# Optimization experiments

Measured on AMD Instinct MI355X. Metric: run time of the kernel, lower is better.

The kernel has to match this reference:

```python
"""Two-layer hybrid decoder trunk (YOCO-style dual path): RG-LRU (Hawk) layer(s) first, then MoBA block-sparse attention layer(s) that all read ONE shared K/V computed from the residual stream after the last RG-LRU layer.

Input  x: (BATCH, SEQ, D_MODEL) float32.
Output y: (BATCH, SEQ, D_MODEL) residual stream after DEPTH layers.

Layer A (Hawk recurrent block): pre-RMSNorm -> combined input projection D -> [x-branch D_RNN | gate D_RNN];
  x-branch: width-4 causal depthwise conv -> RG-LRU (block-diagonal gates, associative scan over positions);
  output = RG-LRU(...) * silu(gate) -> output projection -> residual add.
Shared K/V (computed once): RMSNorm -> K/V projection -> per-head RMS k-norm -> rotary on k -> blocks of 256 + block means.
Layer B (MoBA): pre-RMSNorm -> combined input projection D -> [q (H*Dh) | gate D_ATTN]; q-norm + rotary;
  each query scores fully-past key blocks by q . mean(k), keeps top min(3, #past) plus its own block (causal inside),
  attends over the gathered blocks; output * silu(gate) -> output projection -> residual add.
"""
import jax, jax.numpy as jnp
from jax import lax

D_MODEL = 1024
BATCH = 2
SEQ = 16384
DEPTH = 2

N_A_LAYERS = max(1, DEPTH // 2)
N_B_LAYERS = DEPTH - N_A_LAYERS

D_RNN = D_MODEL
N_RG_BLOCKS = 8
RG_BW = D_RNN // N_RG_BLOCKS
CONV_WIDTH = 4
RG_C = 8.0

N_HEADS = 8
HEAD_DIM = 128
D_ATTN = N_HEADS * HEAD_DIM
MOBA_BLOCK = 256
MOBA_TOPK = 3
Q_CHUNK = 64
ROPE_THETA = 10000.0
EPS = 1e-6
NEG_INF = -1e30


def rms_norm(x, g):
    xf = x.astype(jnp.float32)
    y = xf * lax.rsqrt(jnp.mean(xf * xf, axis=-1, keepdims=True) + EPS)
    return (y * g.astype(jnp.float32)).astype(x.dtype)


def rope(x, pos):
    half = HEAD_DIM // 2
    inv = ROPE_THETA ** (-jnp.arange(half, dtype=jnp.float32) / half)
    ang = pos.astype(jnp.float32)[:, None] * inv[None, :]
    cos = jnp.cos(ang)[None, :, None, :]
    sin = jnp.sin(ang)[None, :, None, :]
    xf = x.astype(jnp.float32)
    x1, x2 = xf[..., :half], xf[..., half:]
    return jnp.concatenate([x1 * cos - x2 * sin, x2 * cos + x1 * sin], axis=-1).astype(x.dtype)


def causal_depthwise_conv(x, w, b):
    S = x.shape[1]
    xp = jnp.pad(x, ((0, 0), (CONV_WIDTH - 1, 0), (0, 0)))
    y = xp[:, 0:S] * w[0]
    for k in range(1, CONV_WIDTH):
        y = y + xp[:, k:k + S] * w[k]
    return y + b


def block_diag_linear(x, w, b):
    B, S, _ = x.shape
    xb = x.reshape(B, S, N_RG_BLOCKS, RG_BW)
    y = jnp.einsum('bsni,nij->bsnj', xb, w).reshape(B, S, D_RNN)
    return y + b


def rg_lru(x, r_w, r_b, i_w, i_b, lam):
    r = jax.nn.sigmoid(block_diag_linear(x, r_w, r_b).astype(jnp.float32))
    i = jax.nn.sigmoid(block_diag_linear(x, i_w, i_b).astype(jnp.float32))
    log_a = -RG_C * r * jax.nn.softplus(-lam.astype(jnp.float32))
    a = jnp.exp(log_a)
    mult = jnp.sqrt(-jnp.expm1(2.0 * log_a))
    bterm = mult * (i * x.astype(jnp.float32))

    def combine(left, right):
        a_l, b_l = left
        a_r, b_r = right
        return a_l * a_r, a_r * b_l + b_r

    _, h = lax.associative_scan(combine, (a, bterm), axis=1)
    return h.astype(x.dtype)


def hawk_layer(x, norm_g, in_w, conv_w, conv_b, r_w, r_b, i_w, i_b, lam, out_w):
    h = rms_norm(x, norm_g)
    u = h @ in_w
    xb, gate = u[..., :D_RNN], u[..., D_RNN:]
    xb = causal_depthwise_conv(xb, conv_w, conv_b)
    y = rg_lru(xb, r_w, r_b, i_w, i_b, lam) * jax.nn.silu(gate)
    return x + y @ out_w


def shared_kv(x, kv_norm_g, kv_w, k_norm_g, pos):
    B, S, _ = x.shape
    h = rms_norm(x, kv_norm_g)
    kv = (h @ kv_w).reshape(B, S, 2, N_HEADS, HEAD_DIM)
    k = rope(rms_norm(kv[:, :, 0], k_norm_g), pos)
    v = kv[:, :, 1]
    nb = -(-S // MOBA_BLOCK)
    pad = nb * MOBA_BLOCK - S
    k = jnp.pad(k, ((0, 0), (0, pad), (0, 0), (0, 0)))
    v = jnp.pad(v, ((0, 0), (0, pad), (0, 0), (0, 0)))
    kb = k.reshape(B, nb, MOBA_BLOCK, N_HEADS, HEAD_DIM).transpose(0, 3, 1, 2, 4)
    vb = v.reshape(B, nb, MOBA_BLOCK, N_HEADS, HEAD_DIM).transpose(0, 3, 1, 2, 4)
    kmean = jnp.mean(kb.astype(jnp.float32), axis=3)
    return kb, vb, kmean


def moba_attention(q, kb, vb, kmean):
    B, S, H, Dh = q.shape
    nb = kb.shape[2]
    topk = min(MOBA_TOPK, nb)
    qh = jnp.transpose(q, (0, 2, 1, 3))
    scale = HEAD_DIM ** -0.5
    blk_ids = jnp.arange(nb)
    gather_blocks = jax.vmap(jax.vmap(lambda t, idx: t[idx]))

    def chunk(c):
        q0 = c * Q_CHUNK
        qc = lax.dynamic_slice_in_dim(qh, q0, Q_CHUNK, axis=2)
        qpos = q0 + jnp.arange(Q_CHUNK)
        own = q0 // MOBA_BLOCK
        g = jnp.einsum('bhqd,bhnd->bhqn', qc.astype(jnp.float32), kmean)
        g = jnp.where(blk_ids < own, g, -jnp.inf)
        _, sel = lax.top_k(g, topk)
        valid = sel < own
        k_sel = gather_blocks(kb, sel)
        v_sel = gather_blocks(vb, sel)
        s_sel = jnp.einsum('bhqd,bhqkld->bhqkl', qc, k_sel).astype(jnp.float32) * scale
        s_sel = jnp.where(valid[..., None], s_sel, NEG_INF)
        k_own = lax.dynamic_index_in_dim(kb, own, axis=2, keepdims=False)
        v_own = lax.dynamic_index_in_dim(vb, own, axis=2, keepdims=False)
        s_own = jnp.einsum('bhqd,bhld->bhql', qc, k_own).astype(jnp.float32) * scale
        kpos = own * MOBA_BLOCK + jnp.arange(MOBA_BLOCK)
        s_own = jnp.where(kpos[None, :] <= qpos[:, None], s_own, NEG_INF)
        s = jnp.concatenate([s_sel.reshape(B, H, Q_CHUNK, topk * MOBA_BLOCK), s_own], axis=-1)
        p = jax.nn.softmax(s, axis=-1).astype(q.dtype)
        p_sel = p[..., :topk * MOBA_BLOCK].reshape(B, H, Q_CHUNK, topk, MOBA_BLOCK)
        p_own = p[..., topk * MOBA_BLOCK:]
        return (jnp.einsum('bhqkl,bhqkld->bhqd', p_sel, v_sel)
                + jnp.einsum('bhql,bhld->bhqd', p_own, v_own))

    o = lax.map(chunk, jnp.arange(S // Q_CHUNK))
    return jnp.transpose(o, (1, 0, 3, 2, 4)).reshape(B, S, H * Dh)


def moba_layer(x, norm_g, in_w, q_norm_g, out_w, kb, vb, kmean, pos):
    B, S, _ = x.shape
    h = rms_norm(x, norm_g)
    u = h @ in_w
    q = u[..., :D_ATTN].reshape(B, S, N_HEADS, HEAD_DIM)
    gate = u[..., D_ATTN:]
    q = rope(rms_norm(q, q_norm_g), pos)
    o = moba_attention(q, kb, vb, kmean) * jax.nn.silu(gate)
    return x + o @ out_w


def setup_inputs(seed: int = 0) -> dict:
    key = jax.random.key(seed)
    ks = jax.random.split(key, 24)
    f32 = jnp.float32
    nA, nB = N_A_LAYERS, N_B_LAYERS

    def nrm(k, shape, scale):
        return jax.random.normal(k, shape, f32) * scale

    x = jax.random.normal(ks[0], (BATCH, SEQ, D_MODEL), f32)
    a_norm = 1.0 + nrm(ks[1], (nA, D_MODEL), 0.02)
    a_in_w = nrm(ks[2], (nA, D_MODEL, 2 * D_RNN), D_MODEL ** -0.5)
    a_conv_w = nrm(ks[3], (nA, CONV_WIDTH, D_RNN), CONV_WIDTH ** -0.5)
    a_conv_b = nrm(ks[4], (nA, D_RNN), 0.02)
    a_r_w = nrm(ks[5], (nA, N_RG_BLOCKS, RG_BW, RG_BW), RG_BW ** -0.5)
    a_r_b = nrm(ks[6], (nA, D_RNN), 0.02)
    a_i_w = nrm(ks[7], (nA, N_RG_BLOCKS, RG_BW, RG_BW), RG_BW ** -0.5)
    a_i_b = nrm(ks[8], (nA, D_RNN), 0.02)
    a_c = jax.random.uniform(ks[9], (nA, D_RNN), f32, 0.9, 0.999)
    a_base = a_c ** (1.0 / RG_C)
    a_lambda = jnp.log(a_base) - jnp.log1p(-a_base)
    a_out_w = nrm(ks[10], (nA, D_RNN, D_MODEL), D_RNN ** -0.5)
    kv_norm = 1.0 + nrm(ks[11], (D_MODEL,), 0.02)
    kv_w = nrm(ks[12], (D_MODEL, 2 * D_ATTN), D_MODEL ** -0.5)
    k_norm = 1.0 + nrm(ks[13], (HEAD_DIM,), 0.02)
    b_norm = 1.0 + nrm(ks[14], (nB, D_MODEL), 0.02)
    b_in_w = nrm(ks[15], (nB, D_MODEL, 2 * D_ATTN), D_MODEL ** -0.5)
    q_norm = 1.0 + nrm(ks[16], (nB, HEAD_DIM), 0.02)
    b_out_w = nrm(ks[17], (nB, D_ATTN, D_MODEL), D_ATTN ** -0.5)
    return {"x": x, "a_norm": a_norm, "a_in_w": a_in_w, "a_conv_w": a_conv_w, "a_conv_b": a_conv_b,
            "a_r_w": a_r_w, "a_r_b": a_r_b, "a_i_w": a_i_w, "a_i_b": a_i_b, "a_lambda": a_lambda,
            "a_out_w": a_out_w, "kv_norm": kv_norm, "kv_w": kv_w, "k_norm": k_norm,
            "b_norm": b_norm, "b_in_w": b_in_w, "q_norm": q_norm, "b_out_w": b_out_w}


def reference(x, a_norm, a_in_w, a_conv_w, a_conv_b, a_r_w, a_r_b, a_i_w, a_i_b, a_lambda,
              a_out_w, kv_norm, kv_w, k_norm, b_norm, b_in_w, q_norm, b_out_w):
    S = x.shape[1]
    pos = jnp.arange(S, dtype=jnp.int32)
    for l in range(N_A_LAYERS):
        x = hawk_layer(x, a_norm[l], a_in_w[l], a_conv_w[l], a_conv_b[l], a_r_w[l], a_r_b[l],
                       a_i_w[l], a_i_b[l], a_lambda[l], a_out_w[l])
    kb, vb, kmean = shared_kv(x, kv_norm, kv_w, k_norm, pos)
    for j in range(N_B_LAYERS):
        x = moba_layer(x, b_norm[j], b_in_w[j], q_norm[j], b_out_w[j], kb, vb, kmean, pos)
    return x
```

## Files before the change

kernel.hip:

```cpp
#include <hip/hip_runtime.h>
#include <cstdio>
#include <cstdint>

#ifndef MK_N_LAUNCHES
#define MK_N_LAUNCHES 1
#endif
#ifndef MK_PHMASK
#define MK_PHMASK 0x7ff
#endif
#ifndef MK_LAST_PHASE
#define MK_LAST_PHASE 10
#endif

namespace pg8 {
#define PG8_LAS __attribute__((address_space(3)))
typedef unsigned short bf16_t;
typedef short bf16x8 __attribute__((ext_vector_type(8)));
typedef float f32x4 __attribute__((ext_vector_type(4)));
typedef unsigned u32x4 __attribute__((ext_vector_type(4)));
typedef unsigned u32x2 __attribute__((ext_vector_type(2)));
constexpr int BM = 256, BK = 64, HALF = 128, HTB = HALF * BK * 2, STAGE_BYTES = 8 * HTB, NXCD = 8, WGM = 8;

__host__ __device__ __forceinline__ int lds_byte(int r, int c) { const int st = (r >> 4) * 2 + (c >> 5), rr = r & 15, cc = c & 31, ob = rr * 64 + cc * 2; return st * 1024 + (ob ^ (((ob >> 9) & 1) << 5)); }
__host__ __device__ __forceinline__ void stage_rc(int b, int& R, int& C) { const int st = b / 1024, sb = b % 1024, swz = sb ^ (((sb >> 9) & 1) << 5); R = (st >> 1) * 16 + swz / 64; C = (st & 1) * 32 + (swz % 64) / 2; }
__host__ __device__ __forceinline__ int perm32(int rho) { const int n = rho >> 4, i = rho & 15; return 8 * (i >> 2) + 4 * n + (i & 3); }

struct Unit { int pm, pn; };
struct Gemm { const bf16_t* A; const bf16_t* Bt; int M, N, K; };

struct StaticOrder {
    int nM, nN, nwg, G, c;
    __host__ __device__ void init(int M, int N, int G_, int c_) { nM = M / BM; nN = N / BM; nwg = nM * nN; G = G_; c = c_; }
    __host__ __device__ bool next(int i, Unit& u) const {
        const long L = (long)i * G + c; if (L >= nwg) return false;
        int wgid = (int)L; { const int q = nwg / NXCD, r = nwg % NXCD, xcd = wgid % NXCD, off = wgid / NXCD; wgid = (xcd < r ? xcd * (q + 1) : r * (q + 1) + (xcd - r) * q) + off; }
        const int nig = WGM * nN, gid = wgid / nig, fm = gid * WGM, gsz = (nM - fm) < WGM ? (nM - fm) : WGM;
        u.pm = fm + ((wgid % nig) % gsz); u.pn = (wgid % nig) / gsz; return true;
    }
    __device__ __forceinline__ void a_ready(const Unit&) const {}
    __device__ __forceinline__ void done(const Unit&) const {}
};

__device__ __forceinline__ unsigned cvt_pk_bf16(float lo, float hi) { unsigned r; asm volatile("v_cvt_pk_bf16_f32 %0, %1, %2" : "=v"(r) : "v"(lo), "v"(hi)); return r; }

template <class Epi, class Sched, bool ALIGN_EPI = false, bool SP2 = false>
__device__ __forceinline__ void gemm_phase(PG8_LAS unsigned char* lds, const Gemm g, const Sched& S, const Epi& E) {
    const int tid = threadIdx.x, wid = __builtin_amdgcn_readfirstlane(tid >> 6), lane = tid & 63, wr = wid >> 2, wc = wid & 3, fr = lane & 15, fq = lane >> 4;
    const int K = g.K, nt = K / BK;
    unsigned voffA[2], voffB[2];
#pragma unroll
    for (int i = 0; i < 2; ++i) { int R, C; stage_rc(tid * 16 + i * 8192, R, C); const int Rb = Epi::PERM ? ((R & ~31) + perm32(R & 31)) : R;
        voffA[i] = (unsigned)(R * K + C) * 2u; voffB[i] = (unsigned)(Rb * K + C) * 2u; }
    const size_t kstep = (size_t)(BK * 2);
    const size_t hstep = (size_t)HALF * K * 2;
    const size_t tstep = 2 * hstep;
    const unsigned ldsw = (unsigned)wid * 1024u;
    const int aoff = lds_byte(wr * 64 + fr, fq * 8), boff = lds_byte(wc * 32 + fr, fq * 8);
#define PG8_SA(b, h) (((b) * 2 + (h)) * HTB)
#define PG8_SB(b, h) ((4 + (b) * 2 + (h)) * HTB)
#define PG8_STAGE(bufoff, gbase, voff) do { _Pragma("unroll") for (int _i = 0; _i < 2; ++_i) \
        __builtin_amdgcn_global_load_lds((const unsigned*)((const char*)(gbase) + (voff)[_i]), (PG8_LAS unsigned*)(lds + (bufoff) + ldsw + _i * 8192), 16, 0, 0); } while (0)
#define PG8_LDA(dst, b, h) do { _Pragma("unroll") for (int m = 0; m < 4; ++m) _Pragma("unroll") for (int k = 0; k < 2; ++k) dst[m][k] = *(const PG8_LAS bf16x8*)(lds + PG8_SA(b, h) + aoff + m * 2048 + k * 1024); } while (0)
#define PG8_LDB(dst, b, h) do { _Pragma("unroll") for (int n = 0; n < 2; ++n) _Pragma("unroll") for (int k = 0; k < 2; ++k) dst[n][k] = *(const PG8_LAS bf16x8*)(lds + PG8_SB(b, h) + boff + n * 2048 + k * 1024); } while (0)
#define PG8_MMA(ai, bj, At, Bt) do { __builtin_amdgcn_s_setprio(1); _Pragma("unroll") for (int m = 0; m < 4; ++m) _Pragma("unroll") for (int n = 0; n < 2; ++n) _Pragma("unroll") for (int k = 0; k < 2; ++k) \
        acc[ai][bj][m][n] = __builtin_amdgcn_mfma_f32_16x16x32_bf16(Bt[n][k], At[m][k], acc[ai][bj][m][n], 0, 0, 0); __builtin_amdgcn_s_setprio(0); } while (0)
#define PG8_WAIT_V(n) asm volatile("s_waitcnt vmcnt(" #n ")" ::: "memory")
#define PG8_WAIT_L(n) asm volatile("s_waitcnt lgkmcnt(" #n ")" ::: "memory")
#define PG8_BAR __builtin_amdgcn_s_barrier()
#define PG8_SCHED __builtin_amdgcn_sched_barrier(0)
    Unit cur, nxt; int ui = 0;
    if (!S.next(0, cur)) return;
    f32x4 acc[2][2][4][2];
#pragma unroll
    for (int a = 0; a < 2; ++a)
#pragma unroll
        for (int b = 0; b < 2; ++b)
#pragma unroll
            for (int m = 0; m < 4; ++m)
#pragma unroll
                for (int n = 0; n < 2; ++n) acc[a][b][m][n] = (f32x4){0.f, 0.f, 0.f, 0.f};
    bf16x8 At[4][2], B0[2][2], B1[2][2];
    const char* cA = (const char*)g.A + (size_t)cur.pm * tstep; const char* cB = (const char*)g.Bt + (size_t)cur.pn * tstep;
    S.a_ready(cur);
    if constexpr (SP2) {
        PG8_STAGE(PG8_SB(0, 0), cB, voffB); PG8_STAGE(PG8_SB(0, 1), cB + hstep, voffB); PG8_STAGE(PG8_SA(0, 0), cA, voffA); PG8_STAGE(PG8_SA(0, 1), cA + hstep, voffA);
        if (wr == 1) PG8_BAR;
        PG8_WAIT_V(2); PG8_BAR;
        PG8_STAGE(PG8_SB(1, 0), cB + kstep, voffB); PG8_STAGE(PG8_SA(1, 0), cA + kstep, voffA); PG8_STAGE(PG8_SB(1, 1), cB + hstep + kstep, voffB);
        PG8_WAIT_V(6); PG8_BAR;
    } else {
        PG8_STAGE(PG8_SB(0, 0), cB, voffB); PG8_STAGE(PG8_SA(0, 0), cA, voffA); PG8_STAGE(PG8_SB(0, 1), cB + hstep, voffB); PG8_STAGE(PG8_SA(0, 1), cA + hstep, voffA);
        if (wr == 1) PG8_BAR;
        PG8_WAIT_V(4); PG8_BAR;
        PG8_STAGE(PG8_SB(1, 0), cB + kstep, voffB); PG8_STAGE(PG8_SA(1, 0), cA + kstep, voffA); PG8_STAGE(PG8_SB(1, 1), cB + hstep + kstep, voffB);
        PG8_WAIT_V(6); PG8_BAR;
    }
    for (;;) {
        const bool has_next = S.next(ui + 1, nxt);
        const char* nA = has_next ? (const char*)g.A + (size_t)nxt.pm * tstep : cA; const char* nB = has_next ? (const char*)g.Bt + (size_t)nxt.pn * tstep : cB;
        for (int t = 0; t < nt; t += 2) {
            const bool last = (t == nt - 2);
            const char* a1 = cA + (size_t)(t + 1) * kstep;
            const char* a2 = last ? nA : cA + (size_t)(t + 2) * kstep; const char* b2 = last ? nB : cB + (size_t)(t + 2) * kstep;
            const char* a3 = a2 + kstep; const char* b3 = b2 + kstep;
            if (last && has_next) S.a_ready(nxt);
            if constexpr (SP2) {
            PG8_LDB(B0, 0, 0); PG8_LDB(B1, 0, 1); PG8_SCHED; PG8_LDA(At, 0, 0); PG8_STAGE(PG8_SA(1, 1), a1 + hstep, voffA);
            PG8_WAIT_V(8); PG8_WAIT_L(0); PG8_BAR; PG8_MMA(0, 0, At, B0); PG8_MMA(0, 1, At, B1); PG8_BAR; PG8_SCHED;
            PG8_LDA(At, 0, 1); PG8_STAGE(PG8_SB(0, 0), b2, voffB); PG8_STAGE(PG8_SB(0, 1), b2 + hstep, voffB); PG8_STAGE(PG8_SA(0, 0), a2, voffA);
            PG8_WAIT_V(8); PG8_WAIT_L(0); PG8_BAR; PG8_MMA(1, 0, At, B0); PG8_MMA(1, 1, At, B1); PG8_BAR; PG8_SCHED;
            PG8_LDB(B0, 1, 0); PG8_LDB(B1, 1, 1); PG8_SCHED; PG8_LDA(At, 1, 0); PG8_STAGE(PG8_SA(0, 1), a2 + hstep, voffA);
            PG8_WAIT_V(8); PG8_WAIT_L(0); PG8_BAR; PG8_MMA(0, 0, At, B0); PG8_MMA(0, 1, At, B1); PG8_BAR; PG8_SCHED;
            PG8_LDA(At, 1, 1); PG8_STAGE(PG8_SB(1, 0), b3, voffB); PG8_STAGE(PG8_SB(1, 1), b3 + hstep, voffB); PG8_STAGE(PG8_SA(1, 0), a3, voffA);
            PG8_WAIT_V(8); PG8_WAIT_L(0); PG8_BAR; PG8_MMA(1, 0, At, B0); PG8_MMA(1, 1, At, B1); PG8_BAR; PG8_SCHED;
            } else {
            PG8_LDB(B0, 0, 0); PG8_SCHED; PG8_LDA(At, 0, 0); PG8_STAGE(PG8_SA(1, 1), a1 + hstep, voffA);
            PG8_WAIT_L(8); PG8_BAR; PG8_WAIT_L(0); PG8_MMA(0, 0, At, B0); PG8_BAR; PG8_SCHED;
            PG8_LDB(B1, 0, 1); PG8_STAGE(PG8_SB(0, 0), b2, voffB);
            PG8_BAR; PG8_WAIT_L(0); PG8_MMA(0, 1, At, B1); PG8_BAR;
            PG8_LDA(At, 0, 1); PG8_STAGE(PG8_SA(0, 0), a2, voffA);
            PG8_BAR; PG8_WAIT_L(0); PG8_MMA(1, 0, At, B0); PG8_BAR; PG8_SCHED;
            PG8_STAGE(PG8_SB(0, 1), b2 + hstep, voffB);
            PG8_WAIT_V(6); PG8_BAR; PG8_MMA(1, 1, At, B1); PG8_BAR;
            PG8_LDB(B0, 1, 0); PG8_SCHED; PG8_LDA(At, 1, 0); PG8_STAGE(PG8_SA(0, 1), a2 + hstep, voffA);
            PG8_WAIT_L(8); PG8_BAR; PG8_WAIT_L(0); PG8_MMA(0, 0, At, B0); PG8_BAR; PG8_SCHED;
            PG8_LDB(B1, 1, 1); PG8_STAGE(PG8_SB(1, 0), b3, voffB);
            PG8_BAR; PG8_WAIT_L(0); PG8_MMA(0, 1, At, B1); PG8_BAR;
            PG8_LDA(At, 1, 1); PG8_STAGE(PG8_SA(1, 0), a3, voffA);
            PG8_BAR; PG8_WAIT_L(0); PG8_MMA(1, 0, At, B0); PG8_BAR; PG8_SCHED;
            PG8_STAGE(PG8_SB(1, 1), b3 + hstep, voffB);
            PG8_WAIT_V(6); PG8_BAR; PG8_MMA(1, 1, At, B1); PG8_BAR;
            }
        }
        if constexpr (ALIGN_EPI) { if (wr == 0) PG8_BAR; }
        E(acc, cur, wr, wc, fr, fq); S.done(cur);
        if (!has_next) break;
#pragma unroll
        for (int a = 0; a < 2; ++a)
#pragma unroll
            for (int b = 0; b < 2; ++b)
#pragma unroll
                for (int m = 0; m < 4; ++m)
#pragma unroll
                    for (int n = 0; n < 2; ++n) acc[a][b][m][n] = (f32x4){0.f, 0.f, 0.f, 0.f};
        cur = nxt; cA = nA; cB = nB; ++ui;
        if constexpr (ALIGN_EPI) { if (wr == 1) PG8_BAR; }
    }
    PG8_WAIT_V(0);
    if constexpr (!ALIGN_EPI) { if (wr == 0) PG8_BAR; }
    PG8_BAR;
#undef PG8_SA
#undef PG8_SB
#undef PG8_STAGE
#undef PG8_LDA
#undef PG8_LDB
#undef PG8_MMA
#undef PG8_WAIT_V
#undef PG8_WAIT_L
#undef PG8_BAR
#undef PG8_SCHED
}
}

constexpr int NBATCH = 2, SEQ = 16384, T = NBATCH * SEQ, DM = 1024, NH = 8, HD = 128, NBLK = 64, BLK = 256;
constexpr float EPS = 1e-6f;
constexpr float QSCALE = 0.088388347648318440f * 1.4426950408889634f;

constexpr size_t MiB = 1u << 20;
constexpr size_t WS_CTL = 0, CTL_ZERO_BYTES = 1 * MiB;
constexpr size_t WS_WAIN = 2 * MiB, WS_WAOUT = 6 * MiB, WS_WB1 = 8 * MiB, WS_WBOUT = 16 * MiB, WS_WRG = 18 * MiB;
constexpr size_t WS_RS0 = 19 * MiB;
constexpr size_t WS_SSQ1 = 20 * MiB;
constexpr size_t WS_ROPE = 22 * MiB;
constexpr size_t WS_SUMA = 30 * MiB, WS_SUMB = 30 * MiB + 512 * 1024;
constexpr size_t WS_KMEAN = 31 * MiB;
constexpr size_t WS_ENT = 32 * MiB;
constexpr size_t WS_OFFS = 34 * MiB;
constexpr size_t WS_LSE = 36 * MiB;
constexpr size_t SLOT = 64 * MiB;
constexpr size_t WS_S0 = 1 * SLOT;
constexpr size_t WS_S1 = 2 * SLOT;
constexpr size_t WS_S2 = 3 * SLOT;
constexpr size_t WS_S3 = 4 * SLOT;
constexpr size_t WS_S6 = 7 * SLOT;
constexpr size_t WS_END = 8 * SLOT;
constexpr int OFFS_PITCH = 72;
constexpr int CW_BAR = 4096;
constexpr int CW_NTOT = 16384;

constexpr int LDS_BYTES = 163840;
constexpr int MISC_OFF = LDS_BYTES - 256;

#define GAS __attribute__((address_space(1)))
#define LAS __attribute__((address_space(3)))
typedef unsigned short bf16;
typedef unsigned v4u __attribute__((ext_vector_type(4)));
typedef unsigned v2u __attribute__((ext_vector_type(2)));
typedef float f32x4 __attribute__((ext_vector_type(4)));
typedef float f32x16 __attribute__((ext_vector_type(16)));
typedef short bf16x8 __attribute__((ext_vector_type(8)));
typedef short s16x4 __attribute__((ext_vector_type(4)));
#define LDS_WAIT() asm volatile("s_waitcnt lgkmcnt(0)" ::: "memory")
#define VM_WAIT() asm volatile("s_waitcnt vmcnt(0)" ::: "memory")
#define SBAR() __builtin_amdgcn_sched_barrier(0)

__device__ __forceinline__ unsigned f2bf(float f) { unsigned u = __builtin_bit_cast(unsigned, f); return (u + 0x7fffu + ((u >> 16) & 1u)) >> 16; }
__device__ __forceinline__ unsigned pk2(float lo, float hi) { return pg8::cvt_pk_bf16(lo, hi); }
__device__ __forceinline__ float bflo(unsigned w) { return __builtin_bit_cast(float, w << 16); }
__device__ __forceinline__ float bfhi(unsigned w) { return __builtin_bit_cast(float, w & 0xffff0000u); }
__device__ __forceinline__ float bf1(unsigned short h) { return __builtin_bit_cast(float, ((unsigned)h) << 16); }
__device__ __forceinline__ float fast_exp2(float x) { return __builtin_amdgcn_exp2f(x); }
__device__ __forceinline__ float sigmoidf_(float v) { return __builtin_amdgcn_rcpf(1.f + fast_exp2(-v * 1.4426950408889634f)); }
__device__ __forceinline__ float siluf_(float v) { return v * sigmoidf_(v); }

#define XB_TMO      128
#define XB_XCNT(j)  (256  + 64 * (j))
#define XB_XSUB(j)  (1280 + 64 * (j))
#define XB_XGEN(j)  (2304 + 64 * (j))
#define XB_TOP      3328
#define XB_TOPGEN   3392
#define XCD_BAR_WORDS 3456
#define XB_SPIN_CAP (1u << 20)
__device__ __forceinline__ unsigned xb_ld(unsigned* p)              { return __hip_atomic_load(p, __ATOMIC_RELAXED, __HIP_MEMORY_SCOPE_AGENT); }
__device__ __forceinline__ unsigned xb_add(unsigned* p, unsigned v) { return __hip_atomic_fetch_add(p, v, __ATOMIC_RELAXED, __HIP_MEMORY_SCOPE_AGENT); }
__device__ __forceinline__ unsigned xb_xcc_id() { return (unsigned)__builtin_amdgcn_s_getreg((3 << 11) | 20) & 0xFu; }
#define XB_SPIN(cond, bar) do { unsigned _sp = 0; while (cond) { __builtin_amdgcn_s_sleep(1); \
    if ((++_sp & 255u) == 0u) { if (xb_ld(&(bar)[XB_TMO])) break; if (_sp > XB_SPIN_CAP) { atomicAdd(&(bar)[XB_TMO], 1u); break; } } } } while (0)
struct XcdBarrier { unsigned* bar; unsigned x; volatile LAS unsigned* st; };
__device__ __forceinline__ XcdBarrier xcd_barrier_post(unsigned* bar, volatile LAS unsigned* st) {
    XcdBarrier b; b.bar = bar; b.x = xb_xcc_id(); b.st = st;
    if (threadIdx.x == 0) (void)xb_add(&bar[XB_XCNT(b.x)], 1u);
    return b;
}
__device__ __forceinline__ void xcd_barrier_complete(unsigned* bar, unsigned x, unsigned& nloc, unsigned& nx) {
    const unsigned G = gridDim.x * gridDim.y * gridDim.z;
    unsigned sum, cnt, mine, sp = 0u;
    for (;;) {
        sum = 0u; cnt = 0u; mine = 0u;
#pragma unroll
        for (unsigned j = 0; j < 16; ++j) { const unsigned c = xb_ld(&bar[XB_XCNT(j)]); sum += c; cnt += (c > 0u) ? 1u : 0u; mine = (j == x) ? c : mine; }
        if (sum == G) break;
        __builtin_amdgcn_s_sleep(1);
        if ((++sp & 255u) == 0u) { if (xb_ld(&bar[XB_TMO])) break; if (sp > XB_SPIN_CAP) { atomicAdd(&bar[XB_TMO], 1u); break; } }
    }
    nloc = mine > 0u ? mine : 1u; nx = cnt > 0u ? cnt : 1u;
}
__device__ __forceinline__ void xcd_barrier(const XcdBarrier& b) {
    asm volatile("s_waitcnt vmcnt(0)" ::: "memory");
    __syncthreads();
    if (threadIdx.x == 0) {
        unsigned* bar = b.bar;
        __builtin_amdgcn_s_waitcnt(0);
        unsigned nloc = b.st[0], nx = b.st[1];
        if (nloc == 0u) { xcd_barrier_complete(bar, b.x, nloc, nx); b.st[0] = nloc; b.st[1] = nx; }
        const unsigned old = xb_add(&bar[XB_XSUB(b.x)], 1u);
        const unsigned gen = old / nloc;
        if (old + 1u == (gen + 1u) * nloc) {
            __builtin_amdgcn_fence(__ATOMIC_RELEASE, "agent");
            asm volatile("s_waitcnt vmcnt(0)" ::: "memory");
            const unsigned og = xb_add(&bar[XB_TOP], 1u);
            const unsigned tg = og / nx;
            if (og + 1u == (tg + 1u) * nx) xb_add(&bar[XB_TOPGEN], 1u);
            else XB_SPIN(xb_ld(&bar[XB_TOPGEN]) == tg, bar);
            __builtin_amdgcn_fence(__ATOMIC_ACQUIRE, "agent");
            xb_add(&bar[XB_XGEN(b.x)], 1u);
            asm volatile("s_waitcnt vmcnt(0)" ::: "memory");
        } else {
            XB_SPIN(xb_ld(&bar[XB_XGEN(b.x)]) == gen, bar);
            __builtin_amdgcn_fence(__ATOMIC_ACQUIRE, "agent");
            asm volatile("s_waitcnt vmcnt(0)" ::: "memory");
        }
    }
    __syncthreads();
}

struct Args { const float* in[18]; float* out; unsigned char* ws; int ph_lo, ph_hi; };
__device__ __forceinline__ const float* inp(int k) {
    const __attribute__((address_space(4))) Args* ap = (const __attribute__((address_space(4))) Args*)__builtin_amdgcn_kernarg_segment_ptr();
    asm volatile("" : "+s"(ap));
    return ap->in[k];
}
struct Frame {
    LAS unsigned char* lds;
    int tid, lane, wave, vcu, G;
    float* out;
    unsigned char* ws;
};
__device__ __forceinline__ float wave_sum(float v) {
#pragma unroll
    for (int o = 1; o < 64; o <<= 1) v += __shfl_xor(v, o);
    return v;
}

namespace pg8 {
struct EpiAll {
    static constexpr bool PERM = true, AFTER_DRAIN = false;
    int mode;
    unsigned char* ws;
    float* xout;
    __device__ __forceinline__ void operator()(const f32x4 (&acc)[2][2][4][2], const Unit& u, int wr, int wc, int fr, int fq) const {
        const int row0 = u.pm * BM + wr * 64 + fr;
        bf16_t* const o0 = (bf16_t*)(ws + (mode == 1 ? WS_S3 : WS_S1)); bf16_t* const o1 = (bf16_t*)(ws + WS_S2); bf16_t* const o2 = (bf16_t*)(ws + WS_S0); bf16_t* const o3 = (bf16_t*)(ws + WS_S6);
        const float* const rs = (const float*)(ws + (mode == 0 ? WS_RS0 : WS_SSQ1)); float* const ssq = (float*)(ws + WS_SSQ1);
        if (mode == 0 || mode == 2) {
            const int tt = u.pn >> 2; const bool act = (mode == 0) ? (tt == 1) : (tt == 3);
            bf16_t* base = tt == 0 ? o0 : (tt == 1 ? o1 : (tt == 2 ? o2 : o3)); const int col0 = (u.pn & 3) * BM + wc * 32 + 8 * fq;
#pragma unroll
            for (int ai = 0; ai < 2; ++ai)
#pragma unroll
                for (int m = 0; m < 4; ++m) { const int row = row0 + ai * HALF + m * 16; float s;
                    if (mode == 0) s = rs[row];
                    else { const f32x4* sp = (const f32x4*)(rs + (size_t)row * 16); const f32x4 s0 = sp[0], s1 = sp[1], s2 = sp[2], s3 = sp[3];
                        const float tot = ((s0[0] + s0[1]) + (s0[2] + s0[3])) + ((s1[0] + s1[1]) + (s1[2] + s1[3])) + ((s2[0] + s2[1]) + (s2[2] + s2[3])) + ((s3[0] + s3[1]) + (s3[2] + s3[3]));
                        s = 1.0f / sqrtf(tot * (1.0f / DM) + EPS); }
                    bf16_t* rowp = base + (size_t)row * DM + col0;
#pragma unroll
                    for (int bj = 0; bj < 2; ++bj) { f32x4 v0 = acc[ai][bj][m][0] * s, v1 = acc[ai][bj][m][1] * s;
                        if (act) {
#pragma unroll
                            for (int j = 0; j < 4; ++j) { v0[j] = siluf_(v0[j]); v1[j] = siluf_(v1[j]); } }
                        u32x4 w; w.x = cvt_pk_bf16(v0[0], v0[1]); w.y = cvt_pk_bf16(v0[2], v0[3]); w.z = cvt_pk_bf16(v1[0], v1[1]); w.w = cvt_pk_bf16(v1[2], v1[3]);
                        *(u32x4*)(rowp + bj * HALF) = w; } }
        } else if (mode == 1) {
            const float* const xin = inp(0);
            const int col0 = u.pn * BM + wc * 32 + 8 * fq;
#pragma unroll
            for (int ai = 0; ai < 2; ++ai)
#pragma unroll
                for (int m = 0; m < 4; ++m) { const int row = row0 + ai * HALF + m * 16; const size_t off = (size_t)row * DM + col0; float ss = 0.f;
#pragma unroll
                    for (int bj = 0; bj < 2; ++bj) { const f32x4 xa = *(const f32x4*)(xin + off + bj * HALF), xb = *(const f32x4*)(xin + off + bj * HALF + 4);
                        const f32x4 v0 = acc[ai][bj][m][0] + xa, v1 = acc[ai][bj][m][1] + xb;
                        *(f32x4*)(xout + off + bj * HALF) = v0; *(f32x4*)(xout + off + bj * HALF + 4) = v1;
                        ss += ((v0[0] * v0[0] + v0[1] * v0[1]) + (v0[2] * v0[2] + v0[3] * v0[3])) + ((v1[0] * v1[0] + v1[1] * v1[1]) + (v1[2] * v1[2] + v1[3] * v1[3]));
                        u32x4 w; w.x = cvt_pk_bf16(v0[0], v0[1]); w.y = cvt_pk_bf16(v0[2], v0[3]); w.z = cvt_pk_bf16(v1[0], v1[1]); w.w = cvt_pk_bf16(v1[2], v1[3]);
                        *(u32x4*)(o0 + off + bj * HALF) = w; }
                    ss += __shfl_xor(ss, 16); ss += __shfl_xor(ss, 32);
                    if (fq == 0) ssq[(size_t)row * 16 + u.pn * 4 + wc] = ss;
                    asm volatile("" ::: "memory"); }
        } else {
            const int col0 = u.pn * BM + wc * 32 + 8 * fq;
#pragma unroll
            for (int ai = 0; ai < 2; ++ai)
#pragma unroll
                for (int m = 0; m < 4; ++m) { const size_t off = (size_t)(row0 + ai * HALF + m * 16) * DM + col0;
#pragma unroll
                    for (int bj = 0; bj < 2; ++bj) { float* p = xout + off + bj * HALF; const f32x4 xa = *(const f32x4*)p, xb = *(const f32x4*)(p + 4);
                        *(f32x4*)p = acc[ai][bj][m][0] + xa; *(f32x4*)(p + 4) = acc[ai][bj][m][1] + xb; }
                    asm volatile("" ::: "memory"); }
        }
    }
};
}

__device__ __forceinline__ int fperm(int p) { return ((p >> 2) & 1) * 64 + (p >> 5) * 16 + ((p >> 3) & 3) * 4 + (p & 3); }
template <int MODE  >
__device__ __forceinline__ void p0_transpose_item(const float* W, int ldw, int Kd, bf16* WT, int drow0, const float* gain, LAS float* scr, int k0, int n0, int lane) {
    const int nn = n0 + (lane & 31);
    const int sc = (MODE == 1 && nn < 1024) ? ((nn & ~127) + fperm(nn & 127)) : nn;
#pragma unroll 8
    for (int i = 0; i < 32; ++i) { const int kk = 2 * i + (lane >> 5); float v = W[(size_t)(k0 + kk) * ldw + sc]; if (gain) v *= gain[k0 + kk]; scr[kk * 33 + (lane & 31)] = v; }
    LDS_WAIT(); asm volatile("" ::: "memory");
    const int c = lane & 7;
#pragma unroll
    for (int j = 0; j < 4; ++j) { const int n = (lane >> 3) + 8 * j; const LAS float* s = scr + (8 * c) * 33 + n;
        v4u o; o.x = pk2(s[0 * 33], s[1 * 33]); o.y = pk2(s[2 * 33], s[3 * 33]); o.z = pk2(s[4 * 33], s[5 * 33]); o.w = pk2(s[6 * 33], s[7 * 33]);
        *(v4u*)(WT + (size_t)(drow0 + n0 + n) * Kd + k0 + 8 * c) = o; }
    LDS_WAIT(); asm volatile("" ::: "memory");
}
__device__ __forceinline__ void sincos_acc(float angf, float& s, float& c) {
    const double a = (double)angf;
    const double k = __builtin_rint(a * 0.63661977236758134308);
    const double y = __builtin_fma(-k, 1.57079632679489661923, a) - k * 6.123233995736766e-17;
    const double y2 = y * y;
    double sp = -1.0 / 1307674368000.0; sp = sp * y2 + 1.0 / 6227020800.0; sp = sp * y2 - 1.0 / 39916800.0; sp = sp * y2 + 1.0 / 362880.0; sp = sp * y2 - 1.0 / 5040.0; sp = sp * y2 + 1.0 / 120.0; sp = sp * y2 - 1.0 / 6.0; sp = sp * y2 + 1.0;
    const double sy = sp * y;
    double cp = 1.0 / 20922789888000.0; cp = cp * y2 - 1.0 / 87178291200.0; cp = cp * y2 + 1.0 / 479001600.0; cp = cp * y2 - 1.0 / 3628800.0; cp = cp * y2 + 1.0 / 40320.0; cp = cp * y2 - 1.0 / 720.0; cp = cp * y2 + 1.0 / 24.0; cp = cp * y2 - 0.5; cp = cp * y2 + 1.0;
    const int q = ((int)k) & 3;
    const double ss = (q == 0) ? sy : (q == 1) ? cp : (q == 2) ? -sy : -cp;
    const double cc = (q == 0) ? cp : (q == 1) ? -sy : (q == 2) ? -cp : sy;
    s = (float)ss; c = (float)cc;
}
__device__ __forceinline__ void p0_prologue(Frame& F) {
    static constexpr float ROPE_INV[64] = {
        1.000000000e+00f, 8.659643531e-01f, 7.498942018e-01f, 6.493816376e-01f, 5.623413324e-01f, 4.869675338e-01f, 4.216965139e-01f, 3.651741147e-01f, 3.162277639e-01f, 2.738419771e-01f, 2.371373773e-01f, 2.053525001e-01f, 1.778279394e-01f, 1.539926529e-01f, 1.333521456e-01f, 1.154781953e-01f,
        1.000000015e-01f, 8.659642935e-02f, 7.498942316e-02f, 6.493816525e-02f, 5.623413250e-02f, 4.869675264e-02f, 4.216964915e-02f, 3.651741147e-02f, 3.162277490e-02f, 2.738419548e-02f, 2.371373773e-02f, 2.053525113e-02f, 1.778279431e-02f, 1.539926510e-02f, 1.333521400e-02f, 1.154781971e-02f,
        9.999999776e-03f, 8.659643121e-03f, 7.498942316e-03f, 6.493816152e-03f, 5.623413250e-03f, 4.869675264e-03f, 4.216964822e-03f, 3.651741194e-03f, 3.162277630e-03f, 2.738419687e-03f, 2.371373819e-03f, 2.053525066e-03f, 1.778279431e-03f, 1.539926510e-03f, 1.333521446e-03f, 1.154782018e-03f,
        1.000000047e-03f, 8.659643354e-04f, 7.498941850e-04f, 6.493816036e-04f, 5.623413017e-04f, 4.869675322e-04f, 4.216965172e-04f, 3.651741135e-04f, 3.162277571e-04f, 2.738419571e-04f, 2.371373703e-04f, 2.053525095e-04f, 1.778279402e-04f, 1.539926598e-04f, 1.333521504e-04f, 1.154782003e-04f};
    LAS float* scr = (LAS float*)(F.lds + F.wave * 16384);
    const int gw = F.vcu * 8 + F.wave, NGW = F.G * 8;
    bf16* WAIN = (bf16*)(F.ws + WS_WAIN); bf16* WAOUT = (bf16*)(F.ws + WS_WAOUT); bf16* WB1 = (bf16*)(F.ws + WS_WB1); bf16* WBOUT = (bf16*)(F.ws + WS_WBOUT); bf16* WRG = (bf16*)(F.ws + WS_WRG);
    constexpr int I0 = 16 * 64, I1 = 16 * 32, I2 = 16 * 64, I3 = 16 * 64, I4 = 16 * 32, I5 = 16 * 8;
    constexpr int NITEMS = I0 + I1 + I2 + I3 + I4 + I5;
    for (int it = gw; it < NITEMS; it += NGW) {
        int r = it;
        if (r < I0) { p0_transpose_item<0>(inp(2), 2048, DM, WAIN, 0, inp(1), scr, (r / 64) * 64, (r % 64) * 32, F.lane); continue; } r -= I0;
        if (r < I1) { p0_transpose_item<0>(inp(10), 1024, DM, WAOUT, 0, nullptr, scr, (r / 32) * 64, (r % 32) * 32, F.lane); continue; } r -= I1;
        if (r < I2) { p0_transpose_item<1>(inp(12), 2048, DM, WB1, 0, inp(11), scr, (r / 64) * 64, (r % 64) * 32, F.lane); continue; } r -= I2;
        if (r < I3) { p0_transpose_item<1>(inp(15), 2048, DM, WB1, 2048, inp(14), scr, (r / 64) * 64, (r % 64) * 32, F.lane); continue; } r -= I3;
        if (r < I4) { p0_transpose_item<0>(inp(17), 1024, DM, WBOUT, 0, nullptr, scr, (r / 32) * 64, (r % 32) * 32, F.lane); continue; } r -= I4;
        { const int mat = r >> 3, sub = r & 7, n = mat >> 1, which = mat & 1;
          const float* W = (which ? inp(7) : inp(5)) + (size_t)n * 128 * 128;
          p0_transpose_item<0>(W, 128, 128, WRG, n * 256 + which * 128, nullptr, scr, (sub >> 2) * 64, (sub & 3) * 32, F.lane); }
    }
    bf16* XB = (bf16*)(F.ws + WS_S0); float* RS0 = (float*)(F.ws + WS_RS0);
    for (int m = gw; m < T; m += NGW) {
        const f32x4* xr = (const f32x4*)(inp(0) + (size_t)m * DM) + F.lane;
        f32x4 v[4]; float s = 0.f;
#pragma unroll
        for (int j = 0; j < 4; ++j) { v[j] = xr[64 * j]; s += (v[j][0] * v[j][0] + v[j][1] * v[j][1]) + (v[j][2] * v[j][2] + v[j][3] * v[j][3]); }
        s = wave_sum(s);
        if (F.lane == 0) RS0[m] = 1.0f / sqrtf(s * (1.0f / DM) + EPS);
        v2u* o8 = (v2u*)(XB + (size_t)m * DM) + F.lane;
#pragma unroll
        for (int j = 0; j < 4; ++j) { v2u w; w.x = pk2(v[j][0], v[j][1]); w.y = pk2(v[j][2], v[j][3]); o8[64 * j] = w; }
    }
    float* RC = (float*)(F.ws + WS_ROPE); float* RSn = RC + (size_t)SEQ * 64;
    for (int idx = gw * 64 + F.lane; idx < SEQ * 64; idx += NGW * 64) {
        const int pos = idx >> 6, i = idx & 63;
        const float inv = ROPE_INV[i];
        const float ang = (float)pos * inv; float s, c; sincos_acc(ang, s, c);
        RC[idx] = c; RSn[idx] = s;
    }
}

constexpr int XB_PITCH = 272;
constexpr int XB_TILE = 256 * XB_PITCH;
__device__ __forceinline__ void scan_unit(Frame& F, const bool PASS2, int b, int c, int n) {
    LAS unsigned char* XBt = F.lds; LAS unsigned char* SGt = F.lds + XB_TILE;
    const bf16* UX = (const bf16*)(F.ws + WS_S1); const bf16* SG = (const bf16*)(F.ws + WS_S2); bf16* Y = (bf16*)(F.ws + WS_S0);
    float* SUMA = (float*)(F.ws + WS_SUMA); float* SUMB = (float*)(F.ws + WS_SUMB);
    const int t0 = c * BLK; const size_t rowbase = (size_t)b * SEQ + t0;
    {
        const int cg = F.tid & 15, tr = F.tid >> 4, chb = n * 128 + cg * 8;
        float w[4][8], bia[8];
#pragma unroll
        for (int k = 0; k < 4; ++k) { const f32x4 a = *(const f32x4*)(inp(3) + k * DM + chb), bb = *(const f32x4*)(inp(3) + k * DM + chb + 4);
            w[k][0] = a[0]; w[k][1] = a[1]; w[k][2] = a[2]; w[k][3] = a[3]; w[k][4] = bb[0]; w[k][5] = bb[1]; w[k][6] = bb[2]; w[k][7] = bb[3]; }
        { const f32x4 a = *(const f32x4*)(inp(4) + chb), bb = *(const f32x4*)(inp(4) + chb + 4); bia[0] = a[0]; bia[1] = a[1]; bia[2] = a[2]; bia[3] = a[3]; bia[4] = bb[0]; bia[5] = bb[1]; bia[6] = bb[2]; bia[7] = bb[3]; }
        v4u raw[11];
#pragma unroll
        for (int i = 0; i < 11; ++i) { const int t = 8 * tr + i - 3; const bool ok = (c > 0) || (t >= 0);
            raw[i] = ok ? *(const v4u*)(UX + (size_t)((long)rowbase + t) * DM + chb) : (v4u){0u, 0u, 0u, 0u}; }
#pragma unroll
        for (int i = 0; i < 8; ++i) { float o[8];
#pragma unroll
            for (int e = 0; e < 8; ++e) o[e] = bia[e];
#pragma unroll
            for (int k = 0; k < 4; ++k) { const v4u r = raw[i + k];
                o[0] += w[k][0] * bflo(r.x); o[1] += w[k][1] * bfhi(r.x); o[2] += w[k][2] * bflo(r.y); o[3] += w[k][3] * bfhi(r.y);
                o[4] += w[k][4] * bflo(r.z); o[5] += w[k][5] * bfhi(r.z); o[6] += w[k][6] * bflo(r.w); o[7] += w[k][7] * bfhi(r.w); }
            v4u pk; pk.x = pk2(o[0], o[1]); pk.y = pk2(o[2], o[3]); pk.z = pk2(o[4], o[5]); pk.w = pk2(o[6], o[7]);
            *(LAS v4u*)(XBt + (8 * tr + i) * XB_PITCH + cg * 16) = pk; }
    }
    if (PASS2) {
#pragma unroll
        for (int it = 0; it < 8; ++it) { const int id = F.tid + 512 * it, row = id >> 4, ch = id & 15;
            const v4u v = *(const v4u*)(SG + (rowbase + row) * DM + n * 128 + ch * 8);
            *(LAS v4u*)(SGt + row * XB_PITCH + ch * 16) = v; }
    }
    __syncthreads();
    {
        const int w = F.wave, cl = F.lane & 15, q = F.lane >> 4;
        const bf16* WRG = (const bf16*)(F.ws + WS_WRG);
        bf16x8 Br[4], Bi[4];
#pragma unroll
        for (int ks = 0; ks < 4; ++ks) { Br[ks] = *(const bf16x8*)(WRG + (size_t)(n * 256 + 16 * w + cl) * 128 + 32 * ks + 8 * q);
                                         Bi[ks] = *(const bf16x8*)(WRG + (size_t)(n * 256 + 128 + 16 * w + cl) * 128 + 32 * ks + 8 * q); }
        const int ch = n * 128 + 16 * w + cl;
        const float rb = inp(6)[ch], ib = inp(8)[ch], lam = inp(9)[ch];
        const float z = -lam; const float sp = fmaxf(z, 0.f) + log1pf(expf(-fabsf(z)));
        const float c8 = -8.0f * sp;
        float Arun = 1.f, Brun = 0.f, h = 0.f;
        if (PASS2) {
            for (int cc = 0; cc < c; ++cc) { const float A = SUMA[(size_t)(b * 64 + cc) * DM + ch], Bv = SUMB[(size_t)(b * 64 + cc) * DM + ch]; h = A * h + Bv; }
        }
        for (int mt = 0; mt < 16; ++mt) {
            pg8::f32x4 accR = {0.f, 0.f, 0.f, 0.f}, accI = {0.f, 0.f, 0.f, 0.f};
#pragma unroll
            for (int ks = 0; ks < 4; ++ks) { const bf16x8 a = *(const LAS bf16x8*)(XBt + (16 * mt + cl) * XB_PITCH + (32 * ks + 8 * q) * 2);
                accR = __builtin_amdgcn_mfma_f32_16x16x32_bf16(a, Br[ks], accR, 0, 0, 0);
                accI = __builtin_amdgcn_mfma_f32_16x16x32_bf16(a, Bi[ks], accI, 0, 0, 0); }
            float av[4], bv[4]; float Ac = 1.f, Bc = 0.f;
#pragma unroll
            for (int r = 0; r < 4; ++r) { const int tok = 16 * mt + 4 * q + r;
                const float xv = bf1(*(const LAS unsigned short*)(XBt + tok * XB_PITCH + (16 * w + cl) * 2));
                const float rg = sigmoidf_(accR[r] + rb), ig = sigmoidf_(accI[r] + ib);
                const float la = c8 * rg; const float a = fast_exp2(la * 1.4426950408889634f);
                const float x2 = 2.f * la;
                float em1;
                if (x2 > -0.3f) { float pz = 1.0f / 720.0f; pz = pz * x2 + 1.0f / 120.0f; pz = pz * x2 + 1.0f / 24.0f; pz = pz * x2 + 1.0f / 6.0f; pz = pz * x2 + 0.5f; pz = pz * x2 + 1.0f; em1 = -x2 * pz; }
                else em1 = 1.0f - a * a;
                const float mult = sqrtf(em1);
                av[r] = a; bv[r] = mult * ig * xv;
                Bc = a * Bc + bv[r]; Ac *= a; }
            float Ak[4], Bk[4];
#pragma unroll
            for (int k = 0; k < 4; ++k) { Ak[k] = __shfl(Ac, cl + 16 * k); Bk[k] = __shfl(Bc, cl + 16 * k); }
            if (!PASS2) {
#pragma unroll
                for (int k = 0; k < 4; ++k) { Brun = Ak[k] * Brun + Bk[k]; Arun *= Ak[k]; }
            } else {
                float hq = h;
#pragma unroll
                for (int k = 0; k < 3; ++k) if (k < q) hq = Ak[k] * hq + Bk[k];
#pragma unroll
                for (int r = 0; r < 4; ++r) { const int tok = 16 * mt + 4 * q + r; hq = av[r] * hq + bv[r];
                    LAS unsigned short* sp2 = (LAS unsigned short*)(SGt + tok * XB_PITCH + (16 * w + cl) * 2);
                    const float g = bf1(*sp2); *sp2 = (unsigned short)f2bf(hq * g); }
#pragma unroll
                for (int k = 0; k < 4; ++k) h = Ak[k] * h + Bk[k];
            }
        }
        if (!PASS2) { if (q == 0) { SUMA[(size_t)(b * 64 + c) * DM + ch] = Arun; SUMB[(size_t)(b * 64 + c) * DM + ch] = Brun; } }
    }
    __syncthreads();
    if (PASS2) {
#pragma unroll
        for (int it = 0; it < 8; ++it) { const int id = F.tid + 512 * it, row = id >> 4, ch = id & 15;
            const v4u v = *(const LAS v4u*)(SGt + row * XB_PITCH + ch * 16);
            *(v4u*)(Y + (rowbase + row) * DM + n * 128 + ch * 8) = v; }
        __syncthreads();
    }
}

__device__ __forceinline__ void fix_unit(Frame& F, int b, int blk, int h, int which  ) {
    bf16* BUF = (bf16*)(F.ws + (which ? WS_S0 : WS_S1));
    const float* G = which ? inp(16) : inp(13);
    const float* RC = (const float*)(F.ws + WS_ROPE); const float* RSn = RC + (size_t)SEQ * 64;
    LAS float* red = (LAS float*)F.lds;
    const int k16 = F.tid & 15, ts = F.tid >> 4;
    float g[8];
    { const f32x4 a = *(const f32x4*)(G + 4 * k16), bb = *(const f32x4*)(G + 64 + 4 * k16); g[0] = a[0]; g[1] = a[1]; g[2] = a[2]; g[3] = a[3]; g[4] = bb[0]; g[5] = bb[1]; g[6] = bb[2]; g[7] = bb[3]; }
    const float osc = which ? QSCALE : 1.0f;
    float km[8] = {0.f, 0.f, 0.f, 0.f, 0.f, 0.f, 0.f, 0.f};
#pragma unroll 2
    for (int it = 0; it < 8; ++it) {
        const int tl = ts + 32 * it, pos = blk * BLK + tl; const size_t row = (size_t)b * SEQ + pos;
        bf16* p = BUF + row * DM + h * 128 + 8 * k16;
        const v4u raw = *(const v4u*)p;
        float v[8] = {bflo(raw.x), bfhi(raw.x), bflo(raw.y), bfhi(raw.y), bflo(raw.z), bfhi(raw.z), bflo(raw.w), bfhi(raw.w)};
        float ss = 0.f;
#pragma unroll
        for (int e = 0; e < 8; ++e) ss += v[e] * v[e];
        ss += __shfl_xor(ss, 1); ss += __shfl_xor(ss, 2); ss += __shfl_xor(ss, 4); ss += __shfl_xor(ss, 8);
        const float rinv = 1.0f / sqrtf(ss * (1.0f / HD) + EPS);
        const f32x4 cs = *(const f32x4*)(RC + (size_t)pos * 64 + 4 * k16), sn = *(const f32x4*)(RSn + (size_t)pos * 64 + 4 * k16);
        float o[8];
#pragma unroll
        for (int e = 0; e < 4; ++e) { const float x1 = v[e] * rinv * g[e], x2 = v[4 + e] * rinv * g[4 + e];
            o[e] = (x1 * cs[e] - x2 * sn[e]) * osc; o[4 + e] = (x2 * cs[e] + x1 * sn[e]) * osc; }
#pragma unroll
        for (int e = 0; e < 8; ++e) km[e] += o[e];
        v4u w; w.x = pk2(o[0], o[1]); w.y = pk2(o[2], o[3]); w.z = pk2(o[4], o[5]); w.w = pk2(o[6], o[7]);
        *(v4u*)p = w;
    }
    if (which == 0) {
#pragma unroll
        for (int e = 0; e < 8; ++e) red[ts * 128 + 8 * k16 + e] = km[e];
        __syncthreads();
        if (F.tid < 128) { float s = 0.f;
#pragma unroll 8
            for (int j = 0; j < 32; ++j) s += red[j * 128 + F.tid];
            ((float*)(F.ws + WS_KMEAN))[((size_t)(b * NH + h) * NBLK + blk) * HD + F.tid] = s * (1.0f / BLK); }
        __syncthreads();
    }
}

#define KSWZ(row, colB) ((row) * 256 + ((colB) ^ (((row) & 7) << 4)))
__device__ __forceinline__ int crow(int r, int hi) { return (r & 3) + 8 * (r >> 2) + 4 * hi; }
__device__ __forceinline__ int v_st(int k, int c) { const int kk = (k & ~0xC) | ((k & 4) << 1) | ((k & 8) >> 1); return ((kk >> 3) * 4 + (c >> 5)) * 512 + ((kk & 7) * 32 + (c & 31)) * 2; }
__device__ __forceinline__ int v_rd_base(int lane) { return ((lane & 3) << 3) | (((lane >> 2) & 3) << 6) | (((lane >> 4) & 1) << 5) | (((lane >> 5) & 1) << 8); }
constexpr int v_rd_off(int d0, int ks, int half) { return d0 * 512 + ks * 4096 + half * 2048; }
template <int OFF> __device__ __forceinline__ s16x4 tr_read(int vb) {
    s16x4 r; asm volatile("ds_read_b64_tr_b16 %0, %1 offset:%2" : "=&v"(r) : "v"(vb), "i"(OFF) : "memory"); return r;
}
__device__ __forceinline__ void qkt_acc(f32x16& p0, f32x16& p1, const LAS unsigned char* Ks, const bf16x8 (&qr)[8], int r32, int hi) {
#pragma unroll
    for (int d0 = 0; d0 < 8; ++d0) { const int cb = (d0 * 16 + hi * 8) * 2;
        const bf16x8 b0 = *(const LAS bf16x8*)(Ks + KSWZ(r32, cb));
        const bf16x8 b1 = *(const LAS bf16x8*)(Ks + KSWZ(32 + r32, cb));
        p0 = __builtin_amdgcn_mfma_f32_32x32x16_bf16(b0, qr[d0], p0, 0, 0, 0);
        p1 = __builtin_amdgcn_mfma_f32_32x32x16_bf16(b1, qr[d0], p1, 0, 0, 0); }
}
template <int D0> __device__ __forceinline__ void pv_one(f32x16& od, int vb, bf16x8 pa0, bf16x8 pa1, bf16x8 pa2, bf16x8 pa3) {
    const s16x4 l0 = tr_read<v_rd_off(D0, 0, 0)>(vb), h0 = tr_read<v_rd_off(D0, 0, 1)>(vb), l1 = tr_read<v_rd_off(D0, 1, 0)>(vb), h1 = tr_read<v_rd_off(D0, 1, 1)>(vb);
    const s16x4 l2 = tr_read<v_rd_off(D0, 2, 0)>(vb), h2 = tr_read<v_rd_off(D0, 2, 1)>(vb), l3 = tr_read<v_rd_off(D0, 3, 0)>(vb), h3 = tr_read<v_rd_off(D0, 3, 1)>(vb);
    asm volatile("s_waitcnt lgkmcnt(0)" ::: "memory"); SBAR();
#define PKV(L, H) (bf16x8){L[0], L[1], L[2], L[3], H[0], H[1], H[2], H[3]}
    od = __builtin_amdgcn_mfma_f32_32x32x16_bf16(PKV(l0, h0), pa0, od, 0, 0, 0);
    od = __builtin_amdgcn_mfma_f32_32x32x16_bf16(PKV(l1, h1), pa1, od, 0, 0, 0);
    od = __builtin_amdgcn_mfma_f32_32x32x16_bf16(PKV(l2, h2), pa2, od, 0, 0, 0);
    od = __builtin_amdgcn_mfma_f32_32x32x16_bf16(PKV(l3, h3), pa3, od, 0, 0, 0);
#undef PKV
}
__device__ __forceinline__ void attn_subtile(f32x16 (&o)[4], float& m, float& l, const LAS unsigned char* Ks, int vb, const bf16x8 (&qr)[8], int r32, int hi, bool diag, int kb0, int qidx) {
    f32x16 p0 = {}, p1 = {};
    qkt_acc(p0, p1, Ks, qr, r32, hi);
    if (diag) {
#pragma unroll
        for (int r = 0; r < 16; ++r) { const int kk = kb0 + crow(r, hi); if (kk > qidx) p0[r] = -1e30f; if (kk + 32 > qidx) p1[r] = -1e30f; }
    }
    float pmax = p0[0];
#pragma unroll
    for (int r = 1; r < 16; ++r) pmax = fmaxf(pmax, p0[r]);
#pragma unroll
    for (int r = 0; r < 16; ++r) pmax = fmaxf(pmax, p1[r]);
    { auto rr = __builtin_amdgcn_permlane32_swap(__float_as_uint(pmax), __float_as_uint(pmax), false, false);
      pmax = fmaxf(__uint_as_float(rr[0]), __uint_as_float(rr[1])); }
    const float mn = fmaxf(m, pmax); const float alpha = fast_exp2(m - mn); m = mn;
    float ps = 0.f;
#pragma unroll
    for (int r = 0; r < 16; ++r) { p0[r] = fast_exp2(p0[r] - mn); ps += p0[r]; }
#pragma unroll
    for (int r = 0; r < 16; ++r) { p1[r] = fast_exp2(p1[r] - mn); ps += p1[r]; }
    { auto rr = __builtin_amdgcn_permlane32_swap(__float_as_uint(ps), __float_as_uint(ps), false, false);
      ps = __uint_as_float(rr[0]) + __uint_as_float(rr[1]); }
    l = l * alpha + ps;
    if (!__all(alpha == 1.0f)) {
#pragma unroll
        for (int d = 0; d < 4; ++d)
#pragma unroll
            for (int r = 0; r < 16; ++r) o[d][r] *= alpha;
    }
    bf16x8 pa0, pa1, pa2, pa3;
#define PK4(P, BASE, OUT) do { unsigned a0 = pk2(P[BASE + 0], P[BASE + 1]), a1 = pk2(P[BASE + 2], P[BASE + 3]);   \
    unsigned b0 = pk2(P[BASE + 4], P[BASE + 5]), b1 = pk2(P[BASE + 6], P[BASE + 7]);                              \
    auto r0 = __builtin_amdgcn_permlane32_swap(a0, b0, false, false); auto r1 = __builtin_amdgcn_permlane32_swap(a1, b1, false, false); \
    v4u w = {r0[0], r1[0], r0[1], r1[1]}; OUT = __builtin_bit_cast(bf16x8, w); } while (0)
    PK4(p0, 0, pa0); PK4(p0, 8, pa1); PK4(p1, 0, pa2); PK4(p1, 8, pa3);
#undef PK4
    pv_one<0>(o[0], vb, pa0, pa1, pa2, pa3); pv_one<1>(o[1], vb, pa0, pa1, pa2, pa3); pv_one<2>(o[2], vb, pa0, pa1, pa2, pa3); pv_one<3>(o[3], vb, pa0, pa1, pa2, pa3);
}
__device__ __forceinline__ void row_store_T(unsigned char* rowp, const f32x16 (&o)[4], float sc, int hi, bool pred) {
#pragma unroll
    for (int j = 0; j < 8; ++j) { const int d0 = j >> 1, g0 = (j & 1) * 2;
        unsigned ax = pk2(o[d0][4 * g0 + 0] * sc, o[d0][4 * g0 + 1] * sc), ay = pk2(o[d0][4 * g0 + 2] * sc, o[d0][4 * g0 + 3] * sc);
        unsigned bx = pk2(o[d0][4 * g0 + 4] * sc, o[d0][4 * g0 + 5] * sc), by = pk2(o[d0][4 * g0 + 6] * sc, o[d0][4 * g0 + 7] * sc);
        auto r0 = __builtin_amdgcn_permlane32_swap(ax, bx, false, false); auto r1 = __builtin_amdgcn_permlane32_swap(ay, by, false, false);
        const v4u w = {r0[0], r1[0], r0[1], r1[1]};
        if (pred) *(v4u*)(rowp + 32 * j + 16 * hi) = w; }
}
__device__ __forceinline__ void row_load_T(const unsigned char* rowp, f32x16 (&v)[4], int hi) {
    v4u w[8];
#pragma unroll
    for (int j = 0; j < 8; ++j) w[j] = *(const v4u*)(rowp + 32 * j + 16 * hi);
#pragma unroll
    for (int j = 0; j < 8; ++j) { const int d0 = j >> 1, g0 = (j & 1) * 2;
        auto r0 = __builtin_amdgcn_permlane32_swap(w[j].x, w[j].z, false, false); auto r1 = __builtin_amdgcn_permlane32_swap(w[j].y, w[j].w, false, false);
        const unsigned ax = r0[0], bx = r0[1], ay = r1[0], by = r1[1];
        v[d0][4 * g0 + 0] = bflo(ax); v[d0][4 * g0 + 1] = bfhi(ax); v[d0][4 * g0 + 2] = bflo(ay); v[d0][4 * g0 + 3] = bfhi(ay);
        v[d0][4 * g0 + 4] = bflo(bx); v[d0][4 * g0 + 5] = bfhi(bx); v[d0][4 * g0 + 6] = bflo(by); v[d0][4 * g0 + 7] = bfhi(by); }
}
constexpr int KIMG = 0, VIMG = 65536, ATT_AUX = 131072;
__device__ __forceinline__ void load_kv_block(Frame& F, int b, int h, int j) {
    const bf16* KB = (const bf16*)(F.ws + WS_S1); const bf16* VB = (const bf16*)(F.ws + WS_S2);
    const size_t base = ((size_t)b * SEQ + (size_t)j * BLK) * DM + h * 128;
    v4u kr[8], vr[8];
#pragma unroll
    for (int it = 0; it < 8; ++it) { const int id = F.tid + 512 * it, row = id >> 4, c = id & 15;
        kr[it] = *(const v4u*)(KB + base + (size_t)row * DM + c * 8); vr[it] = *(const v4u*)(VB + base + (size_t)row * DM + c * 8); }
#pragma unroll
    for (int it = 0; it < 8; ++it) { const int id = F.tid + 512 * it, row = id >> 4, c = id & 15;
        *(LAS v4u*)(F.lds + KIMG + (row >> 6) * 16384 + KSWZ(row & 63, c * 16)) = kr[it];
        *(LAS v4u*)(F.lds + VIMG + (row >> 6) * 16384 + v_st(row & 63, c * 8)) = vr[it]; }
}

__device__ __forceinline__ void select_unit(Frame& F, int b, int h, int qb) {
    LAS unsigned char* KH = F.lds; LAS unsigned char* KL = F.lds + 16384;
    LAS int* cnt = (LAS int*)(F.lds + 32768); LAS int* cursor = cnt + 64; LAS int* offs = cnt + 128; LAS unsigned short* ent = (LAS unsigned short*)(F.lds + 32768 + 1024);
    const float* KM = (const float*)(F.ws + WS_KMEAN) + (size_t)(b * NH + h) * NBLK * HD;
    const bf16* QB = (const bf16*)(F.ws + WS_S0);
    unsigned short* ENT = (unsigned short*)(F.ws + WS_ENT) + (size_t)((b * NH + h) * NBLK + qb) * 768;
    unsigned short* OFFS = (unsigned short*)(F.ws + WS_OFFS) + (size_t)((b * NH + h) * NBLK + qb) * OFFS_PITCH;
    unsigned* NTOT = (unsigned*)(F.ws + WS_CTL) + CW_NTOT + (b * NH + h) * NBLK;
#pragma unroll
    for (int it = 0; it < 2; ++it) { const int id = F.tid + 512 * it, row = id >> 4, c = id & 15;
        const f32x4 a = *(const f32x4*)(KM + row * HD + c * 8), bb = *(const f32x4*)(KM + row * HD + c * 8 + 4);
        float v[8] = {a[0], a[1], a[2], a[3], bb[0], bb[1], bb[2], bb[3]}; unsigned hw[8]; float lo[8];
#pragma unroll
        for (int e = 0; e < 8; ++e) { if (row >= qb) v[e] = 0.f; hw[e] = f2bf(v[e]); lo[e] = v[e] - __builtin_bit_cast(float, hw[e] << 16); }
        v4u wh = {hw[0] | (hw[1] << 16), hw[2] | (hw[3] << 16), hw[4] | (hw[5] << 16), hw[6] | (hw[7] << 16)};
        v4u wl = {pk2(lo[0], lo[1]), pk2(lo[2], lo[3]), pk2(lo[4], lo[5]), pk2(lo[6], lo[7])};
        *(LAS v4u*)(KH + KSWZ(row, c * 16)) = wh; *(LAS v4u*)(KL + KSWZ(row, c * 16)) = wl; }
    if (F.tid < 64) cnt[F.tid] = 0;
    __syncthreads();
    const int r32 = F.lane & 31, hi = F.lane >> 5, ql = 32 * F.wave + r32;
    const size_t tok = (size_t)b * SEQ + qb * BLK + ql;
    bf16x8 qr[8];
#pragma unroll
    for (int d0 = 0; d0 < 8; ++d0) qr[d0] = *(const bf16x8*)(QB + tok * DM + h * 128 + d0 * 16 + hi * 8);
    f32x16 p0 = {}, p1 = {};
    qkt_acc(p0, p1, KH, qr, r32, hi); qkt_acc(p0, p1, KL, qr, r32, hi);
    float cv[32]; int ci[32];
#pragma unroll
    for (int r = 0; r < 16; ++r) { const int j0 = crow(r, hi), j1 = 32 + crow(r, hi);
        cv[r] = j0 < qb ? p0[r] : -INFINITY; ci[r] = j0; cv[16 + r] = j1 < qb ? p1[r] : -INFINITY; ci[16 + r] = j1; }
    float tv[3]; int ti[3];
#pragma unroll
    for (int pass = 0; pass < 3; ++pass) { float bv = -INFINITY; int bi = 1000;
#pragma unroll
        for (int r = 0; r < 32; ++r) { const bool excl = (pass > 0 && ci[r] == ti[0]) || (pass > 1 && ci[r] == ti[1]);
            const bool take = !excl && ((cv[r] > bv) || (cv[r] == bv && ci[r] < bi)); bv = take ? cv[r] : bv; bi = take ? ci[r] : bi; }
        tv[pass] = bv; ti[pass] = bi; }
    float mv[6]; int mi[6];
#pragma unroll
    for (int k = 0; k < 3; ++k) { mv[k] = tv[k]; mi[k] = ti[k]; mv[3 + k] = __shfl_xor(tv[k], 32); mi[3 + k] = __shfl_xor(ti[k], 32); }
    int fi[3];
#pragma unroll
    for (int pass = 0; pass < 3; ++pass) { float bv = -INFINITY; int bi = 1000;
#pragma unroll
        for (int r = 0; r < 6; ++r) { const bool excl = (pass > 0 && mi[r] == fi[0]) || (pass > 1 && mi[r] == fi[1]);
            const bool take = !excl && ((mv[r] > bv) || (mv[r] == bv && mi[r] < bi)); bv = take ? mv[r] : bv; bi = take ? mi[r] : bi; }
        fi[pass] = bi; }
    const int i1 = fi[0], i2 = fi[1], i3 = fi[2];
    const int nv = qb < 3 ? qb : 3;
    const int js[3] = {i1, i2, i3};
    if (hi == 0) {
#pragma unroll
        for (int s = 0; s < 3; ++s) if (s < nv) __hip_atomic_fetch_add(&cnt[js[s]], 1, __ATOMIC_RELAXED, __HIP_MEMORY_SCOPE_WORKGROUP);
    }
    __syncthreads();
    if (F.wave == 0) {
        const int c = cnt[F.lane]; int incl = c;
#pragma unroll
        for (int o = 1; o < 64; o <<= 1) { const int t = __shfl_up(incl, o); if (F.lane >= o) incl += t; }
        offs[F.lane + 1] = incl; cursor[F.lane] = incl - c; if (F.lane == 0) offs[0] = 0;
        OFFS[F.lane + 1] = (unsigned short)incl; if (F.lane == 0) OFFS[0] = 0;
        if (F.lane < qb && c > 0) atomicAdd(&NTOT[F.lane], (unsigned)c);
    }
    __syncthreads();
    if (hi == 0) {
#pragma unroll
        for (int s = 0; s < 3; ++s) if (s < nv) { const int idx = __hip_atomic_fetch_add(&cursor[js[s]], 1, __ATOMIC_RELAXED, __HIP_MEMORY_SCOPE_WORKGROUP); ent[idx] = (unsigned short)(ql | (s << 8)); }
    }
    __syncthreads();
    const int tot = offs[64];
    for (int i = F.tid; i < tot; i += 512) ENT[i] = ent[i];
    __syncthreads();
}

__device__ __forceinline__ void gathered_attention(Frame& F) {
    LAS int* PFX = (LAS int*)(F.lds + ATT_AUX); LAS int* NT = PFX + 1024; LAS int* TMP = NT + 1024;
    LAS int* cumI = TMP + 1024; LAS int* segoff = cumI + 64; LAS int* qinfo = segoff + 64;
    const unsigned* NTOT = (const unsigned*)(F.ws + WS_CTL) + CW_NTOT;
    const bf16* QB = (const bf16*)(F.ws + WS_S0);
    unsigned char* PART = F.ws + WS_S3; float* LSE = (float*)(F.ws + WS_LSE);
    for (int i = F.tid; i < 1024; i += 512) { const int n = (int)NTOT[i]; NT[i] = n; PFX[i] = (n + 255) >> 8; }
    __syncthreads();
    for (int d = 1; d < 1024; d <<= 1) {
        for (int i = F.tid; i < 1024; i += 512) TMP[i] = PFX[i] + (i >= d ? PFX[i - d] : 0);
        __syncthreads();
        for (int i = F.tid; i < 1024; i += 512) PFX[i] = TMP[i];
        __syncthreads();
    }
    const int S_tot = PFX[1023];
    const int s_lo = (int)(((long)F.vcu * S_tot) / F.G), s_hi = (int)(((long)(F.vcu + 1) * S_tot) / F.G);
    const int r32 = F.lane & 31, hi = F.lane >> 5;
    const int vbase = (int)(uintptr_t)(F.lds + VIMG) + v_rd_base(F.lane);
    int cur_u = -1, ub = 0, uh = 0, uj = 0;
    for (int s = s_lo; s < s_hi; ++s) {
        int lo = 0, hi_ = 1023;
        while (lo < hi_) { const int mid = (lo + hi_) >> 1; if (PFX[mid] > s) hi_ = mid; else lo = mid + 1; }
        const int u = lo; const int k = s - (u ? PFX[u - 1] : 0); const int n = NT[u];
        __syncthreads();
        if (u != cur_u) {
            cur_u = u; ub = u >> 9; uh = (u >> 6) & 7; uj = u & 63;
            load_kv_block(F, ub, uh, uj);
            if (F.wave == 0) {
                const int qb = F.lane; int o0 = 0, o1 = 0;
                if (qb > uj) { const unsigned short* OF = (const unsigned short*)(F.ws + WS_OFFS) + (size_t)((ub * NH + uh) * NBLK + qb) * OFFS_PITCH; o0 = OF[uj]; o1 = OF[uj + 1]; }
                int incl = o1 - o0;
#pragma unroll
                for (int o = 1; o < 64; o <<= 1) { const int t = __shfl_up(incl, o); if (F.lane >= o) incl += t; }
                cumI[qb] = incl; segoff[qb] = o0;
            }
        }
        __syncthreads();
        if (F.tid < 256) {
            const int e = k * 256 + F.tid; int info = -1;
            if (e < n) {
                int a = 0, c = 63;
                while (a < c) { const int mid = (a + c) >> 1; if (cumI[mid] > e) c = mid; else a = mid + 1; }
                const int qb = a; const int idx = e - (qb ? cumI[qb - 1] : 0);
                const unsigned short en = ((const unsigned short*)(F.ws + WS_ENT))[(size_t)((ub * NH + uh) * NBLK + qb) * 768 + segoff[qb] + idx];
                info = (qb * BLK + (en & 255)) | ((en >> 8) << 16);
            }
            qinfo[F.tid] = info;
        }
        __syncthreads();
        const int info = qinfo[32 * F.wave + r32]; const bool valid = info >= 0;
        if (__any(valid)) {
            const int pos = valid ? (info & 0xffff) : 0, slot = valid ? (info >> 16) : 0;
            const size_t tok = (size_t)ub * SEQ + pos;
            bf16x8 qr[8];
#pragma unroll
            for (int d0 = 0; d0 < 8; ++d0) qr[d0] = *(const bf16x8*)(QB + tok * DM + uh * 128 + d0 * 16 + hi * 8);
            f32x16 o[4] = {}; float m = -1e30f, l = 0.f;
#pragma unroll 1
            for (int t = 0; t < 4; ++t) attn_subtile(o, m, l, F.lds + KIMG + t * 16384, vbase + t * 16384, qr, r32, hi, false, 0, 0);
            const float il = __builtin_amdgcn_rcpf(l);
            const size_t prow = (tok * NH + uh) * 3 + slot;
            row_store_T(PART + prow * 256, o, il, hi, valid);
            if (valid && hi == 0) LSE[(tok * NH + uh) * 4 + slot] = m + __builtin_amdgcn_logf(l);
        }
    }
    __syncthreads();
}

__device__ __forceinline__ void own_unit(Frame& F, int b, int h, int qb) {
    bf16* QB = (bf16*)(F.ws + WS_S0); const bf16* SG2 = (const bf16*)(F.ws + WS_S6);
    const unsigned char* PART = F.ws + WS_S3; const float* LSE = (const float*)(F.ws + WS_LSE);
    load_kv_block(F, b, h, qb);
    __syncthreads();
    const int r32 = F.lane & 31, hi = F.lane >> 5, w = F.wave, ql = 32 * w + r32;
    const int vbase = (int)(uintptr_t)(F.lds + VIMG) + v_rd_base(F.lane);
    const size_t tok = (size_t)b * SEQ + qb * BLK + ql;
    bf16x8 qr[8];
#pragma unroll
    for (int d0 = 0; d0 < 8; ++d0) qr[d0] = *(const bf16x8*)(QB + tok * DM + h * 128 + d0 * 16 + hi * 8);
    f32x16 o[4] = {}; float m = -1e30f, l = 0.f;
    const int tdiag = w >> 1;
#pragma unroll 1
    for (int t = 0; t <= tdiag; ++t) attn_subtile(o, m, l, F.lds + KIMG + t * 16384, vbase + t * 16384, qr, r32, hi, t == tdiag, 64 * t, ql);
    const int nv = qb < 3 ? qb : 3;
    float L[3]; float Mx = m;
#pragma unroll
    for (int s = 0; s < 3; ++s) { L[s] = (s < nv) ? LSE[(tok * NH + h) * 4 + s] : -1e30f; Mx = fmaxf(Mx, L[s]); }
    const float wo = fast_exp2(m - Mx); float den = l * wo;
#pragma unroll
    for (int d = 0; d < 4; ++d)
#pragma unroll
        for (int r = 0; r < 16; ++r) o[d][r] *= wo;
#pragma unroll 1
    for (int s = 0; s < nv; ++s) {
        const float ws_ = fast_exp2(L[s] - Mx); den += ws_;
        f32x16 pv[4]; row_load_T(PART + ((tok * NH + h) * 3 + s) * 256, pv, hi);
#pragma unroll
        for (int d = 0; d < 4; ++d)
#pragma unroll
            for (int r = 0; r < 16; ++r) o[d][r] += ws_ * pv[d][r];
    }
    const float iden = __builtin_amdgcn_rcpf(den);
    { f32x16 gv[4]; row_load_T((const unsigned char*)(SG2 + tok * DM + h * 128), gv, hi);
#pragma unroll
      for (int d = 0; d < 4; ++d)
#pragma unroll
          for (int r = 0; r < 16; ++r) o[d][r] *= gv[d][r]; }
    row_store_T((unsigned char*)(QB + tok * DM + h * 128), o, iden, hi, true);
    __syncthreads();
}

constexpr int N_PHASES = 11;
__global__ void __launch_bounds__(512, 2) hawk_moba_fwd(Args args) {
    extern __shared__ __attribute__((aligned(16))) unsigned char lds_raw[];
    Frame F;
    F.lds = (LAS unsigned char*)lds_raw;
    F.tid = threadIdx.x; F.lane = F.tid & 63; F.wave = __builtin_amdgcn_readfirstlane(F.tid >> 6);
    F.G = gridDim.x; { const int bx = blockIdx.x; F.vcu = (F.G % 8 == 0) ? (bx % 8) * (F.G / 8) + bx / 8 : bx; }
    F.out = args.out; F.ws = args.ws;
    volatile LAS unsigned* MISC = (volatile LAS unsigned*)(F.lds + MISC_OFF);
    if (F.tid < 64) MISC[F.tid] = 0u;
    __syncthreads();
    unsigned* ctl = (unsigned*)(F.ws + WS_CTL);
    XcdBarrier bar; bar.bar = ctl + CW_BAR; bar.x = 0; bar.st = nullptr;
    const int lo = args.ph_lo, hi = args.ph_hi;
    if (hi - lo > 1) bar = xcd_barrier_post(ctl + CW_BAR, MISC + 8);
#define IN(k) (lo <= (k) && (k) < hi)
#define SEAM(k) do { if (IN(k) && IN((k) + 1)) xcd_barrier(bar); } while (0)

#define RUN_GEMM(MODE, AOFF, BOFF, NN) do { \
        pg8::Gemm g{(const pg8::bf16_t*)(F.ws + (AOFF)), (const pg8::bf16_t*)(F.ws + (BOFF)), T, (NN), DM}; \
        pg8::EpiAll E{(MODE), F.ws, F.out}; pg8::StaticOrder S; S.init(T, (NN), F.G, (int)blockIdx.x); \
        pg8::gemm_phase<pg8::EpiAll, pg8::StaticOrder, true, true>(F.lds, g, S, E); } while (0)
    if (IN(0)) { p0_prologue(F); } SEAM(0);
    if (IN(1)) { RUN_GEMM(0, WS_S0, WS_WAIN, 2048); } SEAM(1);
    if (IN(2)) { for (int u = F.vcu; u < 1024; u += F.G) scan_unit(F, false, u >> 9, (u >> 3) & 63, u & 7); } SEAM(2);
    if (IN(3)) { for (int u = F.vcu; u < 1024; u += F.G) scan_unit(F, true, u >> 9, (u >> 3) & 63, u & 7); } SEAM(3);
    if (IN(4)) { RUN_GEMM(1, WS_S0, WS_WAOUT, DM); } SEAM(4);
    if (IN(5)) { RUN_GEMM(2, WS_S3, WS_WB1, 4096); } SEAM(5);
    if (IN(6)) { for (int u = F.vcu; u < 2048; u += F.G) fix_unit(F, (u >> 10) & 1, (u >> 4) & 63, (u >> 1) & 7, u & 1); } SEAM(6);
    if (IN(7)) { for (int u = F.vcu; u < 1024; u += F.G) { const int qb = u & 63; if (qb > 0) select_unit(F, u >> 9, (u >> 6) & 7, qb); } } SEAM(7);
    if (IN(8)) { gathered_attention(F); } SEAM(8);
    if (IN(9)) { for (int u = F.vcu; u < 1024; u += F.G) own_unit(F, u >> 9, (u >> 6) & 7, u & 63); } SEAM(9);
    if (IN(10)) { RUN_GEMM(3, WS_S0, WS_WBOUT, DM); }
#undef RUN_GEMM
#undef IN
#undef SEAM
}

extern "C" void kernel_launch(void* const* d_in, const int* in_sizes, int n_in, void* d_out, int out_size, void* d_ws, size_t ws_size, hipStream_t stream) {
    static int grid = 0;
    if (grid == 0) {
        if (n_in != 18 || in_sizes[0] != T * DM || out_size != T * DM || ws_size < WS_END) { fprintf(stderr, "kernel_launch: unexpected shapes (n_in %d, in0 %d, out %d, ws %zu < %zu)\n", n_in, n_in > 0 ? in_sizes[0] : -1, out_size, ws_size, (size_t)WS_END); grid = -1; return; }
        int dev = 0, cus = 0, per_cu = 0;
        if (hipGetDevice(&dev) != hipSuccess || hipDeviceGetAttribute(&cus, hipDeviceAttributeMultiprocessorCount, dev) != hipSuccess) { grid = -1; return; }
        if (hipFuncSetAttribute((const void*)hawk_moba_fwd, hipFuncAttributeMaxDynamicSharedMemorySize, LDS_BYTES) != hipSuccess) { fprintf(stderr, "kernel_launch: hipFuncSetAttribute failed\n"); grid = -1; return; }
        if (hipOccupancyMaxActiveBlocksPerMultiprocessor(&per_cu, (const void*)hawk_moba_fwd, 512, LDS_BYTES) != hipSuccess || per_cu < 1) { fprintf(stderr, "kernel_launch: occupancy query says %d blocks per CU\n", per_cu); (void)hipGetLastError(); grid = -1; return; }
        grid = cus;
    }
    if (grid < 0) return;
    (void)hipMemsetAsync((char*)d_ws + WS_CTL, 0, CTL_ZERO_BYTES, stream);
    Args a{};
    for (int i = 0; i < 18; ++i) a.in[i] = (const float*)d_in[i];
    a.out = (float*)d_out; a.ws = (unsigned char*)d_ws;
#if MK_N_LAUNCHES == 1
    a.ph_lo = 0; a.ph_hi = N_PHASES;
    hipLaunchKernelGGL(hawk_moba_fwd, dim3(grid), dim3(512), LDS_BYTES, stream, a);
#else
    for (int p = 0; p <= MK_LAST_PHASE; ++p) { a.ph_lo = p; a.ph_hi = p + 1; hipLaunchKernelGGL(hawk_moba_fwd, dim3(grid), dim3(512), LDS_BYTES, stream, a); }
#endif
}
```

Measured before the change: 1.403 ms.

## Fuse q/k norm, rope and k-means into GEMM epilogue; restructure RG-LRU scan and gathered attention

The mode-2 GEMM epilogue now applies per-head RMS norm, rotary and q scaling to the K and Q tiles and writes the block key means directly, so the separate fix phase (phase 6) is dropped. The RG-LRU scan is rewritten: it stores per-segment carries and folds the prefix in parallel across lanes, uses a swizzled LDS layout, hoists the gate loads and uses cheaper sigmoid and sqrt intrinsics. Gathered attention switches to a dynamic tile queue with double-buffered Q loads. Repeat and probe macros are also added for timing experiments, but they are off by default. The cost is more LDS traffic and extra barriers inside the epilogue, along with much more complex code.

New measurement: 1.266 ms. -9.8%, faster.

```diff
diff --git a/kernel.hip b/kernel.hip
--- a/kernel.hip
+++ b/kernel.hip
@@ -7,6 +7,9 @@
 #endif
 #ifndef MK_PHMASK
 #define MK_PHMASK 0x7ff
+#endif
+#ifndef MK_REPEAT
+#define MK_REPEAT (-1)
 #endif
 #ifndef MK_LAST_PHASE
 #define MK_LAST_PHASE 10
@@ -177,6 +180,7 @@
 constexpr size_t WS_ENT = 32 * MiB;
 constexpr size_t WS_OFFS = 34 * MiB;
 constexpr size_t WS_LSE = 36 * MiB;
+constexpr size_t WS_SEGA = 44 * MiB, WS_SEGB = 46 * MiB;
 constexpr size_t SLOT = 64 * MiB;
 constexpr size_t WS_S0 = 1 * SLOT;
 constexpr size_t WS_S1 = 2 * SLOT;
@@ -283,6 +287,7 @@
 struct Frame {
     LAS unsigned char* lds;
     int tid, lane, wave, vcu, G;
+    bool probe;
     float* out;
     unsigned char* ws;
 };
@@ -298,11 +303,74 @@
     int mode;
     unsigned char* ws;
     float* xout;
+    bool probe;
+    PG8_LAS float* ex;
     __device__ __forceinline__ void operator()(const f32x4 (&acc)[2][2][4][2], const Unit& u, int wr, int wc, int fr, int fq) const {
         const int row0 = u.pm * BM + wr * 64 + fr;
         bf16_t* const o0 = (bf16_t*)(ws + (mode == 1 ? WS_S3 : WS_S1)); bf16_t* const o1 = (bf16_t*)(ws + WS_S2); bf16_t* const o2 = (bf16_t*)(ws + WS_S0); bf16_t* const o3 = (bf16_t*)(ws + WS_S6);
         const float* const rs = (const float*)(ws + (mode == 0 ? WS_RS0 : WS_SSQ1)); float* const ssq = (float*)(ws + WS_SSQ1);
-        if (mode == 0 || mode == 2) {
+        if (mode == 2 && ((u.pn >> 2) == 0 || (u.pn >> 2) == 2)) {
+            const bool isK = (u.pn >> 2) == 0;
+            const float* G = isK ? inp(13) : inp(16); const float osc = isK ? 1.0f : QSCALE;
+            const int i0 = 16 * wc + 4 * fq;
+            const f32x4 glo = *(const f32x4*)(G + i0), ghi = *(const f32x4*)(G + 64 + i0);
+            const float* RC = (const float*)(ws + WS_ROPE); const float* RSn = RC + (size_t)SEQ * 64;
+            bf16_t* base = isK ? o0 : o2; const int col0 = (u.pn & 3) * BM + wc * 32 + 8 * fq;
+            PG8_LAS float* SS = ex; PG8_LAS float* KM = ex + 2048;
+            float rsv[8];
+#pragma unroll
+            for (int ai = 0; ai < 2; ++ai)
+#pragma unroll
+                for (int m = 0; m < 4; ++m) { const int row = row0 + ai * HALF + m * 16;
+                    const f32x4* sp = (const f32x4*)(rs + (size_t)row * 16); const f32x4 s0 = sp[0], s1 = sp[1], s2 = sp[2], s3 = sp[3];
+                    const float tot = ((s0[0] + s0[1]) + (s0[2] + s0[3])) + ((s1[0] + s1[1]) + (s1[2] + s1[3])) + ((s2[0] + s2[1]) + (s2[2] + s2[3])) + ((s3[0] + s3[1]) + (s3[2] + s3[3]));
+                    const float sc = 1.0f / sqrtf(tot * (1.0f / DM) + EPS); rsv[ai * 4 + m] = sc;
+#pragma unroll
+                    for (int bj = 0; bj < 2; ++bj) { const f32x4 v0 = acc[ai][bj][m][0] * sc, v1 = acc[ai][bj][m][1] * sc;
+                        float ss = ((v0[0] * v0[0] + v0[1] * v0[1]) + (v0[2] * v0[2] + v0[3] * v0[3])) + ((v1[0] * v1[0] + v1[1] * v1[1]) + (v1[2] * v1[2] + v1[3] * v1[3]));
+                        ss += __shfl_xor(ss, 16); ss += __shfl_xor(ss, 32);
+                        if (fq == 0) SS[((wr * 128 + ai * 64 + m * 16 + fr) * 2 + bj) * 4 + wc] = ss; } }
+            asm volatile("s_waitcnt lgkmcnt(0)" ::: "memory"); __builtin_amdgcn_s_barrier(); asm volatile("" ::: "memory");
+            float cs[2][8];
+#pragma unroll
+            for (int bj = 0; bj < 2; ++bj)
+#pragma unroll
+                for (int e = 0; e < 8; ++e) cs[bj][e] = 0.f;
+#pragma unroll
+            for (int ai = 0; ai < 2; ++ai)
+#pragma unroll
+                for (int m = 0; m < 4; ++m) { const int row = row0 + ai * HALF + m * 16; const int pos = row & (SEQ - 1);
+                    const f32x4 cs4 = *(const f32x4*)(RC + (size_t)pos * 64 + i0), sn4 = *(const f32x4*)(RSn + (size_t)pos * 64 + i0);
+                    bf16_t* rowp = base + (size_t)row * DM + col0;
+#pragma unroll
+                    for (int bj = 0; bj < 2; ++bj) { const f32x4 pt = *(const PG8_LAS f32x4*)&SS[((wr * 128 + ai * 64 + m * 16 + fr) * 2 + bj) * 4];
+                        const float tot = (pt[0] + pt[1]) + (pt[2] + pt[3]);
+                        const float rinv = (1.0f / sqrtf(tot * (1.0f / HD) + EPS)) * rsv[ai * 4 + m];
+                        f32x4 o1, o2;
+#pragma unroll
+                        for (int e = 0; e < 4; ++e) { const float x1 = acc[ai][bj][m][0][e] * rinv * glo[e], x2 = acc[ai][bj][m][1][e] * rinv * ghi[e];
+                            o1[e] = (x1 * cs4[e] - x2 * sn4[e]) * osc; o2[e] = (x2 * cs4[e] + x1 * sn4[e]) * osc; cs[bj][e] += o1[e]; cs[bj][4 + e] += o2[e]; }
+                        u32x4 w; w.x = cvt_pk_bf16(o1[0], o1[1]); w.y = cvt_pk_bf16(o1[2], o1[3]); w.z = cvt_pk_bf16(o2[0], o2[1]); w.w = cvt_pk_bf16(o2[2], o2[3]);
+                        *(u32x4*)(rowp + bj * HALF) = w; } }
+            if (isK) {
+#pragma unroll
+                for (int bj = 0; bj < 2; ++bj)
+#pragma unroll
+                    for (int e = 0; e < 8; ++e) { float v = cs[bj][e]; v += __shfl_xor(v, 1); v += __shfl_xor(v, 2); v += __shfl_xor(v, 4); v += __shfl_xor(v, 8); cs[bj][e] = v; }
+                if (fr == 0) {
+#pragma unroll
+                    for (int bj = 0; bj < 2; ++bj)
+#pragma unroll
+                        for (int e = 0; e < 8; ++e) KM[wr * 256 + bj * 128 + 32 * wc + 8 * fq + e] = cs[bj][e]; }
+                asm volatile("s_waitcnt lgkmcnt(0)" ::: "memory"); __builtin_amdgcn_s_barrier(); asm volatile("" ::: "memory");
+                if (wr == 0 && fr == 0) { float* KMEAN = (float*)(ws + WS_KMEAN);
+#pragma unroll
+                    for (int bj = 0; bj < 2; ++bj) { const int hh = (u.pn & 3) * 2 + bj; float* kp = KMEAN + ((size_t)((u.pm >> 6) * NH + hh) * NBLK + (u.pm & 63)) * HD + 32 * wc + 8 * fq;
+                        const int c = bj * 128 + 32 * wc + 8 * fq;
+#pragma unroll
+                        for (int e = 0; e < 8; ++e) kp[e] = (KM[c + e] + KM[256 + c + e]) * (1.0f / BLK); } }
+            }
+        } else if (mode == 0 || mode == 2) {
             const int tt = u.pn >> 2; const bool act = (mode == 0) ? (tt == 1) : (tt == 3);
             bf16_t* base = tt == 0 ? o0 : (tt == 1 ? o1 : (tt == 2 ? o2 : o3)); const int col0 = (u.pn & 3) * BM + wc * 32 + 8 * fq;
 #pragma unroll
@@ -346,7 +414,8 @@
                 for (int m = 0; m < 4; ++m) { const size_t off = (size_t)(row0 + ai * HALF + m * 16) * DM + col0;
 #pragma unroll
                     for (int bj = 0; bj < 2; ++bj) { float* p = xout + off + bj * HALF; const f32x4 xa = *(const f32x4*)p, xb = *(const f32x4*)(p + 4);
-                        *(f32x4*)p = acc[ai][bj][m][0] + xa; *(f32x4*)(p + 4) = acc[ai][bj][m][1] + xb; }
+                        float* pw = probe ? (float*)(ws + 48 * MiB + (((off + bj * HALF) * 4) & (8 * MiB - 1))) : p;
+                        *(f32x4*)pw = acc[ai][bj][m][0] + xa; *(f32x4*)(pw + 4) = acc[ai][bj][m][1] + xb; }
                     asm volatile("" ::: "memory"); }
         }
     }
@@ -426,22 +495,29 @@
 
 constexpr int XB_PITCH = 272;
 constexpr int XB_TILE = 256 * XB_PITCH;
+__device__ __forceinline__ int xb_addr(int tok, int byteoff) { return tok * XB_PITCH + ((((byteoff >> 4) ^ (((tok >> 6) & 3) << 2)) << 4) | (byteoff & 15)); }
 __device__ __forceinline__ void scan_unit(Frame& F, const bool PASS2, int b, int c, int n) {
     LAS unsigned char* XBt = F.lds; LAS unsigned char* SGt = F.lds + XB_TILE;
     const bf16* UX = (const bf16*)(F.ws + WS_S1); const bf16* SG = (const bf16*)(F.ws + WS_S2); bf16* Y = (bf16*)(F.ws + WS_S0);
-    float* SUMA = (float*)(F.ws + WS_SUMA); float* SUMB = (float*)(F.ws + WS_SUMB);
+    float* SUMA = (float*)(F.ws + WS_SUMA); float* SUMB = (float*)(F.ws + WS_SUMB); float* SEGA = (float*)(F.ws + WS_SEGA); float* SEGB = (float*)(F.ws + WS_SEGB);
     const int t0 = c * BLK; const size_t rowbase = (size_t)b * SEQ + t0;
     {
         const int cg = F.tid & 15, tr = F.tid >> 4, chb = n * 128 + cg * 8;
+        const float* cw = inp(3); const float* cb = inp(4);
         float w[4][8], bia[8];
 #pragma unroll
-        for (int k = 0; k < 4; ++k) { const f32x4 a = *(const f32x4*)(inp(3) + k * DM + chb), bb = *(const f32x4*)(inp(3) + k * DM + chb + 4);
+        for (int k = 0; k < 4; ++k) { const f32x4 a = *(const f32x4*)(cw + k * DM + chb), bb = *(const f32x4*)(cw + k * DM + chb + 4);
             w[k][0] = a[0]; w[k][1] = a[1]; w[k][2] = a[2]; w[k][3] = a[3]; w[k][4] = bb[0]; w[k][5] = bb[1]; w[k][6] = bb[2]; w[k][7] = bb[3]; }
-        { const f32x4 a = *(const f32x4*)(inp(4) + chb), bb = *(const f32x4*)(inp(4) + chb + 4); bia[0] = a[0]; bia[1] = a[1]; bia[2] = a[2]; bia[3] = a[3]; bia[4] = bb[0]; bia[5] = bb[1]; bia[6] = bb[2]; bia[7] = bb[3]; }
+        { const f32x4 a = *(const f32x4*)(cb + chb), bb = *(const f32x4*)(cb + chb + 4); bia[0] = a[0]; bia[1] = a[1]; bia[2] = a[2]; bia[3] = a[3]; bia[4] = bb[0]; bia[5] = bb[1]; bia[6] = bb[2]; bia[7] = bb[3]; }
         v4u raw[11];
 #pragma unroll
         for (int i = 0; i < 11; ++i) { const int t = 8 * tr + i - 3; const bool ok = (c > 0) || (t >= 0);
             raw[i] = ok ? *(const v4u*)(UX + (size_t)((long)rowbase + t) * DM + chb) : (v4u){0u, 0u, 0u, 0u}; }
+        v4u sgv[8];
+        if (PASS2) {
+#pragma unroll
+            for (int it = 0; it < 8; ++it) { const int id = F.tid + 512 * it, row = id >> 4, ch = id & 15; sgv[it] = *(const v4u*)(SG + (rowbase + row) * DM + n * 128 + ch * 8); }
+        }
 #pragma unroll
         for (int i = 0; i < 8; ++i) { float o[8];
 #pragma unroll
@@ -451,13 +527,11 @@
                 o[0] += w[k][0] * bflo(r.x); o[1] += w[k][1] * bfhi(r.x); o[2] += w[k][2] * bflo(r.y); o[3] += w[k][3] * bfhi(r.y);
                 o[4] += w[k][4] * bflo(r.z); o[5] += w[k][5] * bfhi(r.z); o[6] += w[k][6] * bflo(r.w); o[7] += w[k][7] * bfhi(r.w); }
             v4u pk; pk.x = pk2(o[0], o[1]); pk.y = pk2(o[2], o[3]); pk.z = pk2(o[4], o[5]); pk.w = pk2(o[6], o[7]);
-            *(LAS v4u*)(XBt + (8 * tr + i) * XB_PITCH + cg * 16) = pk; }
-    }
-    if (PASS2) {
-#pragma unroll
-        for (int it = 0; it < 8; ++it) { const int id = F.tid + 512 * it, row = id >> 4, ch = id & 15;
-            const v4u v = *(const v4u*)(SG + (rowbase + row) * DM + n * 128 + ch * 8);
-            *(LAS v4u*)(SGt + row * XB_PITCH + ch * 16) = v; }
+            *(LAS v4u*)(XBt + xb_addr(8 * tr + i, cg * 16)) = pk; }
+        if (PASS2) {
+#pragma unroll
+            for (int it = 0; it < 8; ++it) { const int id = F.tid + 512 * it, row = id >> 4, ch = id & 15; *(LAS v4u*)(SGt + xb_addr(row, ch * 16)) = sgv[it]; }
+        }
     }
     __syncthreads();
     {
@@ -468,57 +542,64 @@
         for (int ks = 0; ks < 4; ++ks) { Br[ks] = *(const bf16x8*)(WRG + (size_t)(n * 256 + 16 * w + cl) * 128 + 32 * ks + 8 * q);
                                          Bi[ks] = *(const bf16x8*)(WRG + (size_t)(n * 256 + 128 + 16 * w + cl) * 128 + 32 * ks + 8 * q); }
         const int ch = n * 128 + 16 * w + cl;
-        const float rb = inp(6)[ch], ib = inp(8)[ch], lam = inp(9)[ch];
+        const float rb = inp(6)[ch] * -1.4426950408889634f, ib = inp(8)[ch] * -1.4426950408889634f, lam = inp(9)[ch];
         const float z = -lam; const float sp = fmaxf(z, 0.f) + log1pf(expf(-fabsf(z)));
-        const float c8 = -8.0f * sp;
-        float Arun = 1.f, Brun = 0.f, h = 0.f;
+        const float c8 = -8.0f * sp, c8l = c8 * 1.4426950408889634f;
+        float Arun = 1.f, h = 0.f;
         if (PASS2) {
-            for (int cc = 0; cc < c; ++cc) { const float A = SUMA[(size_t)(b * 64 + cc) * DM + ch], Bv = SUMB[(size_t)(b * 64 + cc) * DM + ch]; h = A * h + Bv; }
+            float Aq = 1.f, Bq = 0.f;
+            { float Av[16], Bv[16];
+#pragma unroll
+              for (int i = 0; i < 16; ++i) { const int cc = 16 * q + i; const bool ok = cc < c; Av[i] = ok ? SUMA[(size_t)(b * 64 + cc) * DM + ch] : 1.f; Bv[i] = ok ? SUMB[(size_t)(b * 64 + cc) * DM + ch] : 0.f; }
+#pragma unroll
+              for (int i = 0; i < 16; ++i) { Bq = Av[i] * Bq + Bv[i]; Aq *= Av[i]; } }
+            float Sa[3], Sb[3];
+#pragma unroll
+            for (int i = 0; i < 3; ++i) { const bool ok = i < q; Sa[i] = ok ? SEGA[(size_t)(b * 256 + 4 * c + i) * DM + ch] : 1.f; Sb[i] = ok ? SEGB[(size_t)(b * 256 + 4 * c + i) * DM + ch] : 0.f; }
+#pragma unroll
+            for (int k = 0; k < 4; ++k) { const float Ak = __shfl(Aq, cl + 16 * k), Bk = __shfl(Bq, cl + 16 * k); h = Ak * h + Bk; }
+#pragma unroll
+            for (int i = 0; i < 3; ++i) h = Sa[i] * h + Sb[i];
         }
+        const int arow = 64 * (cl >> 2) + (cl & 3);
+        int aoffs[4];
+#pragma unroll
+        for (int ks = 0; ks < 4; ++ks) aoffs[ks] = xb_addr(arow, (32 * ks + 8 * q) * 2);
+        const int eoff = xb_addr(64 * q, (16 * w + cl) * 2);
+#pragma unroll 2
         for (int mt = 0; mt < 16; ++mt) {
             pg8::f32x4 accR = {0.f, 0.f, 0.f, 0.f}, accI = {0.f, 0.f, 0.f, 0.f};
 #pragma unroll
-            for (int ks = 0; ks < 4; ++ks) { const bf16x8 a = *(const LAS bf16x8*)(XBt + (16 * mt + cl) * XB_PITCH + (32 * ks + 8 * q) * 2);
+            for (int ks = 0; ks < 4; ++ks) { const bf16x8 a = *(const LAS bf16x8*)(XBt + aoffs[ks] + 4 * mt * XB_PITCH);
                 accR = __builtin_amdgcn_mfma_f32_16x16x32_bf16(a, Br[ks], accR, 0, 0, 0);
                 accI = __builtin_amdgcn_mfma_f32_16x16x32_bf16(a, Bi[ks], accI, 0, 0, 0); }
-            float av[4], bv[4]; float Ac = 1.f, Bc = 0.f;
-#pragma unroll
-            for (int r = 0; r < 4; ++r) { const int tok = 16 * mt + 4 * q + r;
-                const float xv = bf1(*(const LAS unsigned short*)(XBt + tok * XB_PITCH + (16 * w + cl) * 2));
-                const float rg = sigmoidf_(accR[r] + rb), ig = sigmoidf_(accI[r] + ib);
-                const float la = c8 * rg; const float a = fast_exp2(la * 1.4426950408889634f);
-                const float x2 = 2.f * la;
-                float em1;
-                if (x2 > -0.3f) { float pz = 1.0f / 720.0f; pz = pz * x2 + 1.0f / 120.0f; pz = pz * x2 + 1.0f / 24.0f; pz = pz * x2 + 1.0f / 6.0f; pz = pz * x2 + 0.5f; pz = pz * x2 + 1.0f; em1 = -x2 * pz; }
-                else em1 = 1.0f - a * a;
-                const float mult = sqrtf(em1);
-                av[r] = a; bv[r] = mult * ig * xv;
-                Bc = a * Bc + bv[r]; Ac *= a; }
-            float Ak[4], Bk[4];
-#pragma unroll
-            for (int k = 0; k < 4; ++k) { Ak[k] = __shfl(Ac, cl + 16 * k); Bk[k] = __shfl(Bc, cl + 16 * k); }
-            if (!PASS2) {
-#pragma unroll
-                for (int k = 0; k < 4; ++k) { Brun = Ak[k] * Brun + Bk[k]; Arun *= Ak[k]; }
-            } else {
-                float hq = h;
-#pragma unroll
-                for (int k = 0; k < 3; ++k) if (k < q) hq = Ak[k] * hq + Bk[k];
-#pragma unroll
-                for (int r = 0; r < 4; ++r) { const int tok = 16 * mt + 4 * q + r; hq = av[r] * hq + bv[r];
-                    LAS unsigned short* sp2 = (LAS unsigned short*)(SGt + tok * XB_PITCH + (16 * w + cl) * 2);
-                    const float g = bf1(*sp2); *sp2 = (unsigned short)f2bf(hq * g); }
-#pragma unroll
-                for (int k = 0; k < 4; ++k) h = Ak[k] * h + Bk[k];
-            }
+#pragma unroll
+            for (int r = 0; r < 4; ++r) { const int eo = eoff + (4 * mt + r) * XB_PITCH;
+                const float xv = bf1(*(const LAS unsigned short*)(XBt + eo));
+                const float rg = __builtin_amdgcn_rcpf(1.f + fast_exp2(accR[r] * -1.4426950408889634f + rb));
+                const float ig = __builtin_amdgcn_rcpf(1.f + fast_exp2(accI[r] * -1.4426950408889634f + ib));
+                const float a = fast_exp2(c8l * rg);
+                const float x2 = 2.f * c8 * rg;
+                float pz = 1.0f / 120.0f; pz = pz * x2 + 1.0f / 24.0f; pz = pz * x2 + 1.0f / 6.0f; pz = pz * x2 + 0.5f; pz = pz * x2 + 1.0f;
+                const float em1 = (x2 > -0.3f) ? (-x2 * pz) : (1.0f - a * a);
+                const float bt = __builtin_amdgcn_sqrtf(em1) * ig * xv;
+                h = a * h + bt;
+                if (!PASS2) Arun *= a;
+                else { LAS unsigned short* sp2 = (LAS unsigned short*)(SGt + eo); const float g = bf1(*sp2); *sp2 = (unsigned short)f2bf(h * g); } }
         }
-        if (!PASS2) { if (q == 0) { SUMA[(size_t)(b * 64 + c) * DM + ch] = Arun; SUMB[(size_t)(b * 64 + c) * DM + ch] = Brun; } }
+        if (!PASS2) {
+            SEGA[(size_t)(b * 256 + 4 * c + q) * DM + ch] = Arun; SEGB[(size_t)(b * 256 + 4 * c + q) * DM + ch] = h;
+            float Ac = 1.f, Bc = 0.f;
+#pragma unroll
+            for (int k = 0; k < 4; ++k) { const float Ak = __shfl(Arun, cl + 16 * k), Bk = __shfl(h, cl + 16 * k); Bc = Ak * Bc + Bk; Ac *= Ak; }
+            if (q == 0) { SUMA[(size_t)(b * 64 + c) * DM + ch] = Ac; SUMB[(size_t)(b * 64 + c) * DM + ch] = Bc; }
+        }
     }
     __syncthreads();
     if (PASS2) {
 #pragma unroll
         for (int it = 0; it < 8; ++it) { const int id = F.tid + 512 * it, row = id >> 4, ch = id & 15;
-            const v4u v = *(const LAS v4u*)(SGt + row * XB_PITCH + ch * 16);
+            const v4u v = *(const LAS v4u*)(SGt + xb_addr(row, ch * 16));
             *(v4u*)(Y + (rowbase + row) * DM + n * 128 + ch * 8) = v; }
         __syncthreads();
     }
@@ -553,7 +634,7 @@
 #pragma unroll
         for (int e = 0; e < 8; ++e) km[e] += o[e];
         v4u w; w.x = pk2(o[0], o[1]); w.y = pk2(o[2], o[3]); w.z = pk2(o[4], o[5]); w.w = pk2(o[6], o[7]);
-        *(v4u*)p = w;
+        if (F.probe) *(v4u*)(F.ws + 48 * MiB + (((size_t)(p - BUF) * 2) & (8 * MiB - 1))) = w; else *(v4u*)p = w;
     }
     if (which == 0) {
 #pragma unroll
@@ -594,8 +675,13 @@
     od = __builtin_amdgcn_mfma_f32_32x32x16_bf16(PKV(l3, h3), pa3, od, 0, 0, 0);
 #undef PKV
 }
+constexpr float THR2 = 8.0f;
 __device__ __forceinline__ void attn_subtile(f32x16 (&o)[4], float& m, float& l, const LAS unsigned char* Ks, int vb, const bf16x8 (&qr)[8], int r32, int hi, bool diag, int kb0, int qidx) {
-    f32x16 p0 = {}, p1 = {};
+    const bool fresh = m <= -1e29f;
+    const float mref = fresh ? 0.f : m, nm = -mref;
+    f32x16 p0, p1;
+#pragma unroll
+    for (int r = 0; r < 16; ++r) { p0[r] = nm; p1[r] = nm; }
     qkt_acc(p0, p1, Ks, qr, r32, hi);
     if (diag) {
 #pragma unroll
@@ -608,21 +694,26 @@
     for (int r = 0; r < 16; ++r) pmax = fmaxf(pmax, p1[r]);
     { auto rr = __builtin_amdgcn_permlane32_swap(__float_as_uint(pmax), __float_as_uint(pmax), false, false);
       pmax = fmaxf(__uint_as_float(rr[0]), __uint_as_float(rr[1])); }
-    const float mn = fmaxf(m, pmax); const float alpha = fast_exp2(m - mn); m = mn;
+    const bool need = fresh || (pmax > THR2);
+    if (__any(need)) {
+        const float d = need ? pmax : 0.f;
+        const float alpha = fresh ? 0.f : fast_exp2(-d);
+        m = mref + d; l *= alpha;
+#pragma unroll
+        for (int r = 0; r < 16; ++r) { p0[r] -= d; p1[r] -= d; }
+#pragma unroll
+        for (int dd = 0; dd < 4; ++dd)
+#pragma unroll
+            for (int r = 0; r < 16; ++r) o[dd][r] *= alpha;
+    }
     float ps = 0.f;
 #pragma unroll
-    for (int r = 0; r < 16; ++r) { p0[r] = fast_exp2(p0[r] - mn); ps += p0[r]; }
-#pragma unroll
-    for (int r = 0; r < 16; ++r) { p1[r] = fast_exp2(p1[r] - mn); ps += p1[r]; }
+    for (int r = 0; r < 16; ++r) { p0[r] = fast_exp2(p0[r]); ps += p0[r]; }
+#pragma unroll
+    for (int r = 0; r < 16; ++r) { p1[r] = fast_exp2(p1[r]); ps += p1[r]; }
     { auto rr = __builtin_amdgcn_permlane32_swap(__float_as_uint(ps), __float_as_uint(ps), false, false);
       ps = __uint_as_float(rr[0]) + __uint_as_float(rr[1]); }
-    l = l * alpha + ps;
-    if (!__all(alpha == 1.0f)) {
-#pragma unroll
-        for (int d = 0; d < 4; ++d)
-#pragma unroll
-            for (int r = 0; r < 16; ++r) o[d][r] *= alpha;
-    }
+    l += ps;
     bf16x8 pa0, pa1, pa2, pa3;
 #define PK4(P, BASE, OUT) do { unsigned a0 = pk2(P[BASE + 0], P[BASE + 1]), a1 = pk2(P[BASE + 2], P[BASE + 3]);   \
     unsigned b0 = pk2(P[BASE + 4], P[BASE + 5]), b1 = pk2(P[BASE + 6], P[BASE + 7]);                              \
@@ -727,7 +818,7 @@
         for (int o = 1; o < 64; o <<= 1) { const int t = __shfl_up(incl, o); if (F.lane >= o) incl += t; }
         offs[F.lane + 1] = incl; cursor[F.lane] = incl - c; if (F.lane == 0) offs[0] = 0;
         OFFS[F.lane + 1] = (unsigned short)incl; if (F.lane == 0) OFFS[0] = 0;
-        if (F.lane < qb && c > 0) atomicAdd(&NTOT[F.lane], (unsigned)c);
+        if (F.lane < qb && c > 0 && !F.probe) atomicAdd(&NTOT[F.lane], (unsigned)c);
     }
     __syncthreads();
     if (hi == 0) {
@@ -740,70 +831,86 @@
     __syncthreads();
 }
 
+constexpr int P8_MAXSTEPS = 18;
 __device__ __forceinline__ void gathered_attention(Frame& F) {
-    LAS int* PFX = (LAS int*)(F.lds + ATT_AUX); LAS int* NT = PFX + 1024; LAS int* TMP = NT + 1024;
-    LAS int* cumI = TMP + 1024; LAS int* segoff = cumI + 64; LAS int* qinfo = segoff + 64;
+    LAS int* PFX = (LAS int*)(F.lds + ATT_AUX); LAS int* NT = PFX + 1024; LAS int* wtot = NT + 1024;
+    LAS int* cumI = wtot + 16; LAS int* segoff = cumI + 64; LAS int* ctr = segoff + 64; LAS int* qinfo = (LAS int*)(F.lds + ATT_AUX + 9216);
     const unsigned* NTOT = (const unsigned*)(F.ws + WS_CTL) + CW_NTOT;
     const bf16* QB = (const bf16*)(F.ws + WS_S0);
     unsigned char* PART = F.ws + WS_S3; float* LSE = (float*)(F.ws + WS_LSE);
-    for (int i = F.tid; i < 1024; i += 512) { const int n = (int)NTOT[i]; NT[i] = n; PFX[i] = (n + 255) >> 8; }
-    __syncthreads();
-    for (int d = 1; d < 1024; d <<= 1) {
-        for (int i = F.tid; i < 1024; i += 512) TMP[i] = PFX[i] + (i >= d ? PFX[i - d] : 0);
+    {
+        const int n0 = (int)NTOT[2 * F.tid], n1 = (int)NTOT[2 * F.tid + 1]; const int e0 = (n0 + 255) >> 8, e1 = (n1 + 255) >> 8;
+        NT[2 * F.tid] = n0; NT[2 * F.tid + 1] = n1;
+        int incl = e0 + e1;
+#pragma unroll
+        for (int o = 1; o < 64; o <<= 1) { const int t = __shfl_up(incl, o); if (F.lane >= o) incl += t; }
+        if (F.lane == 63) wtot[F.wave] = incl;
         __syncthreads();
-        for (int i = F.tid; i < 1024; i += 512) PFX[i] = TMP[i];
+        int off = 0;
+#pragma unroll
+        for (int w = 0; w < 8; ++w) off += (w < F.wave) ? wtot[w] : 0;
+        PFX[2 * F.tid + 1] = off + incl; PFX[2 * F.tid] = off + incl - e1;
         __syncthreads();
     }
     const int S_tot = PFX[1023];
     const int s_lo = (int)(((long)F.vcu * S_tot) / F.G), s_hi = (int)(((long)(F.vcu + 1) * S_tot) / F.G);
     const int r32 = F.lane & 31, hi = F.lane >> 5;
     const int vbase = (int)(uintptr_t)(F.lds + VIMG) + v_rd_base(F.lane);
-    int cur_u = -1, ub = 0, uh = 0, uj = 0;
-    for (int s = s_lo; s < s_hi; ++s) {
+    int s = s_lo;
+    while (s < s_hi) {
         int lo = 0, hi_ = 1023;
         while (lo < hi_) { const int mid = (lo + hi_) >> 1; if (PFX[mid] > s) hi_ = mid; else lo = mid + 1; }
-        const int u = lo; const int k = s - (u ? PFX[u - 1] : 0); const int n = NT[u];
+        const int u = lo; const int base = u ? PFX[u - 1] : 0; const int n = NT[u];
+        const int k_lo = s - base; int nsteps = PFX[u] - s; if (nsteps > s_hi - s) nsteps = s_hi - s; if (nsteps > P8_MAXSTEPS) nsteps = P8_MAXSTEPS;
+        const int ub = u >> 9, uh = (u >> 6) & 7, uj = u & 63;
         __syncthreads();
-        if (u != cur_u) {
-            cur_u = u; ub = u >> 9; uh = (u >> 6) & 7; uj = u & 63;
-            load_kv_block(F, ub, uh, uj);
-            if (F.wave == 0) {
-                const int qb = F.lane; int o0 = 0, o1 = 0;
-                if (qb > uj) { const unsigned short* OF = (const unsigned short*)(F.ws + WS_OFFS) + (size_t)((ub * NH + uh) * NBLK + qb) * OFFS_PITCH; o0 = OF[uj]; o1 = OF[uj + 1]; }
-                int incl = o1 - o0;
-#pragma unroll
-                for (int o = 1; o < 64; o <<= 1) { const int t = __shfl_up(incl, o); if (F.lane >= o) incl += t; }
-                cumI[qb] = incl; segoff[qb] = o0;
-            }
+        load_kv_block(F, ub, uh, uj);
+        if (F.wave == 0) {
+            const int qb = F.lane; int o0 = 0, o1 = 0;
+            if (qb > uj) { const unsigned short* OF = (const unsigned short*)(F.ws + WS_OFFS) + (size_t)((ub * NH + uh) * NBLK + qb) * OFFS_PITCH; o0 = OF[uj]; o1 = OF[uj + 1]; }
+            int incl = o1 - o0;
+#pragma unroll
+            for (int o = 1; o < 64; o <<= 1) { const int t = __shfl_up(incl, o); if (F.lane >= o) incl += t; }
+            cumI[qb] = incl; segoff[qb] = o0; if (F.lane == 0) ctr[0] = 0;
         }
         __syncthreads();
-        if (F.tid < 256) {
-            const int e = k * 256 + F.tid; int info = -1;
-            if (e < n) {
+        int e_end = 256 * (k_lo + nsteps); if (e_end > n) e_end = n;
+        const int nent = e_end - 256 * k_lo;
+        for (int i = F.tid; i < nsteps * 256; i += 512) {
+            int info = -1;
+            if (i < nent) { const int e = 256 * k_lo + i;
                 int a = 0, c = 63;
                 while (a < c) { const int mid = (a + c) >> 1; if (cumI[mid] > e) c = mid; else a = mid + 1; }
                 const int qb = a; const int idx = e - (qb ? cumI[qb - 1] : 0);
                 const unsigned short en = ((const unsigned short*)(F.ws + WS_ENT))[(size_t)((ub * NH + uh) * NBLK + qb) * 768 + segoff[qb] + idx];
-                info = (qb * BLK + (en & 255)) | ((en >> 8) << 16);
-            }
-            qinfo[F.tid] = info;
+                info = (qb * BLK + (en & 255)) | ((en >> 8) << 16); }
+            qinfo[i] = info;
         }
         __syncthreads();
-        const int info = qinfo[32 * F.wave + r32]; const bool valid = info >= 0;
-        if (__any(valid)) {
-            const int pos = valid ? (info & 0xffff) : 0, slot = valid ? (info >> 16) : 0;
-            const size_t tok = (size_t)ub * SEQ + pos;
-            bf16x8 qr[8];
-#pragma unroll
-            for (int d0 = 0; d0 < 8; ++d0) qr[d0] = *(const bf16x8*)(QB + tok * DM + uh * 128 + d0 * 16 + hi * 8);
-            f32x16 o[4] = {}; float m = -1e30f, l = 0.f;
-#pragma unroll 1
-            for (int t = 0; t < 4; ++t) attn_subtile(o, m, l, F.lds + KIMG + t * 16384, vbase + t * 16384, qr, r32, hi, false, 0, 0);
-            const float il = __builtin_amdgcn_rcpf(l);
-            const size_t prow = (tok * NH + uh) * 3 + slot;
-            row_store_T(PART + prow * 256, o, il, hi, valid);
-            if (valid && hi == 0) LSE[(tok * NH + uh) * 4 + slot] = m + __builtin_amdgcn_logf(l);
+        const int ntiles = (nent + 31) >> 5;
+#define P8_GRAB(T) do { int _t = 0; if (F.lane == 0) _t = __hip_atomic_fetch_add(ctr, 1, __ATOMIC_RELAXED, __HIP_MEMORY_SCOPE_WORKGROUP); T = __builtin_amdgcn_readfirstlane(_t); } while (0)
+#define P8_LOADQ(QR, INFO, T) do { INFO = qinfo[32 * (T) + r32]; const int _pos = INFO >= 0 ? (INFO & 0xffff) : 0; const bf16* _qp = QB + ((size_t)ub * SEQ + _pos) * DM + uh * 128 + hi * 8; \
+        _Pragma("unroll") for (int d0 = 0; d0 < 8; ++d0) QR[d0] = *(const bf16x8*)(_qp + d0 * 16); } while (0)
+#define P8_COMPUTE(QR, INFO) do { const bool _valid = INFO >= 0; const int _pos = _valid ? (INFO & 0xffff) : 0, _slot = _valid ? (INFO >> 16) : 0; const size_t _tok = (size_t)ub * SEQ + _pos; \
+        f32x16 o[4] = {}; float m = -1e30f, l = 0.f; \
+        _Pragma("unroll 1") for (int t = 0; t < 4; ++t) attn_subtile(o, m, l, F.lds + KIMG + t * 16384, vbase + t * 16384, QR, r32, hi, false, 0, 0); \
+        const float _il = __builtin_amdgcn_rcpf(l); \
+        row_store_T(PART + ((_tok * NH + uh) * 3 + _slot) * 256, o, _il, hi, _valid); \
+        if (_valid && hi == 0) LSE[(_tok * NH + uh) * 4 + _slot] = m + __builtin_amdgcn_logf(l); } while (0)
+        bf16x8 qa[8], qb_[8]; int ia = -1, ib = -1; int ta, tb;
+        P8_GRAB(ta);
+        if (ta < ntiles) P8_LOADQ(qa, ia, ta);
+        while (ta < ntiles) {
+            P8_GRAB(tb); if (tb < ntiles) P8_LOADQ(qb_, ib, tb);
+            P8_COMPUTE(qa, ia);
+            if (tb >= ntiles) break;
+            P8_GRAB(ta); if (ta < ntiles) P8_LOADQ(qa, ia, ta);
+            P8_COMPUTE(qb_, ib);
         }
+#undef P8_GRAB
+#undef P8_LOADQ
+#undef P8_COMPUTE
+        s += nsteps;
     }
     __syncthreads();
 }
@@ -847,7 +954,7 @@
       for (int d = 0; d < 4; ++d)
 #pragma unroll
           for (int r = 0; r < 16; ++r) o[d][r] *= gv[d][r]; }
-    row_store_T((unsigned char*)(QB + tok * DM + h * 128), o, iden, hi, true);
+    row_store_T(F.probe ? (F.ws + 48 * MiB + (((tok * DM + h * 128) * 2) & (8 * MiB - 1))) : (unsigned char*)(QB + tok * DM + h * 128), o, iden, hi, true);
     __syncthreads();
 }
 
@@ -858,7 +965,7 @@
     F.lds = (LAS unsigned char*)lds_raw;
     F.tid = threadIdx.x; F.lane = F.tid & 63; F.wave = __builtin_amdgcn_readfirstlane(F.tid >> 6);
     F.G = gridDim.x; { const int bx = blockIdx.x; F.vcu = (F.G % 8 == 0) ? (bx % 8) * (F.G / 8) + bx / 8 : bx; }
-    F.out = args.out; F.ws = args.ws;
+    F.out = args.out; F.ws = args.ws; F.probe = false;
     volatile LAS unsigned* MISC = (volatile LAS unsigned*)(F.lds + MISC_OFF);
     if (F.tid < 64) MISC[F.tid] = 0u;
     __syncthreads();
@@ -871,18 +978,32 @@
 
 #define RUN_GEMM(MODE, AOFF, BOFF, NN) do { \
         pg8::Gemm g{(const pg8::bf16_t*)(F.ws + (AOFF)), (const pg8::bf16_t*)(F.ws + (BOFF)), T, (NN), DM}; \
-        pg8::EpiAll E{(MODE), F.ws, F.out}; pg8::StaticOrder S; S.init(T, (NN), F.G, (int)blockIdx.x); \
+        pg8::EpiAll E{(MODE), F.ws, F.out, F.probe, (LAS float*)(F.lds + pg8::STAGE_BYTES)}; pg8::StaticOrder S; S.init(T, (NN), F.G, (int)blockIdx.x); \
         pg8::gemm_phase<pg8::EpiAll, pg8::StaticOrder, true, true>(F.lds, g, S, E); } while (0)
-    if (IN(0)) { p0_prologue(F); } SEAM(0);
+    if (IN(0)) { for (int rep = 0; rep < (MK_REPEAT == 0 ? 2 : 1); ++rep) { if (rep) xcd_barrier(bar); p0_prologue(F); } } SEAM(0);
     if (IN(1)) { RUN_GEMM(0, WS_S0, WS_WAIN, 2048); } SEAM(1);
-    if (IN(2)) { for (int u = F.vcu; u < 1024; u += F.G) scan_unit(F, false, u >> 9, (u >> 3) & 63, u & 7); } SEAM(2);
-    if (IN(3)) { for (int u = F.vcu; u < 1024; u += F.G) scan_unit(F, true, u >> 9, (u >> 3) & 63, u & 7); } SEAM(3);
+#if MK_REPEAT == 1
+    if (IN(1)) { RUN_GEMM(0, WS_S0, WS_WAIN, 2048); } SEAM(1);
+#endif
+    if (IN(2)) { for (int rep = 0; rep < (MK_REPEAT == 2 ? 2 : 1); ++rep) { if (rep) xcd_barrier(bar); for (int u = F.vcu; u < 1024; u += F.G) scan_unit(F, false, u >> 9, (u >> 3) & 63, u & 7); } } SEAM(2);
+    if (IN(3)) { for (int rep = 0; rep < (MK_REPEAT == 3 ? 2 : 1); ++rep) { if (rep) xcd_barrier(bar); for (int u = F.vcu; u < 1024; u += F.G) scan_unit(F, true, u >> 9, (u >> 3) & 63, u & 7); } } SEAM(3);
     if (IN(4)) { RUN_GEMM(1, WS_S0, WS_WAOUT, DM); } SEAM(4);
+#if MK_REPEAT == 4
+    if (IN(4)) { RUN_GEMM(1, WS_S0, WS_WAOUT, DM); } SEAM(4);
+#endif
     if (IN(5)) { RUN_GEMM(2, WS_S3, WS_WB1, 4096); } SEAM(5);
-    if (IN(6)) { for (int u = F.vcu; u < 2048; u += F.G) fix_unit(F, (u >> 10) & 1, (u >> 4) & 63, (u >> 1) & 7, u & 1); } SEAM(6);
-    if (IN(7)) { for (int u = F.vcu; u < 1024; u += F.G) { const int qb = u & 63; if (qb > 0) select_unit(F, u >> 9, (u >> 6) & 7, qb); } } SEAM(7);
-    if (IN(8)) { gathered_attention(F); } SEAM(8);
-    if (IN(9)) { for (int u = F.vcu; u < 1024; u += F.G) own_unit(F, u >> 9, (u >> 6) & 7, u & 63); } SEAM(9);
+#if MK_REPEAT == 5
+    if (IN(5)) { RUN_GEMM(2, WS_S3, WS_WB1, 4096); } SEAM(5);
+#endif
+    if (IN(7)) { for (int rep = 0; rep < (MK_REPEAT == 7 ? 2 : 1); ++rep) { if (rep) xcd_barrier(bar); F.probe = (MK_REPEAT == 7 && rep == 0); for (int u = F.vcu; u < 1024; u += F.G) { const int qb = u & 63; if (qb > 0) select_unit(F, u >> 9, (u >> 6) & 7, qb); } } } SEAM(7);
+    if (IN(8)) { for (int rep = 0; rep < (MK_REPEAT == 8 ? 2 : 1); ++rep) { if (rep) xcd_barrier(bar); gathered_attention(F); } } SEAM(8);
+    if (IN(9)) { for (int rep = 0; rep < (MK_REPEAT == 9 ? 2 : 1); ++rep) { if (rep) xcd_barrier(bar); F.probe = (MK_REPEAT == 9 && rep == 0); for (int u = F.vcu; u < 1024; u += F.G) own_unit(F, u >> 9, (u >> 6) & 7, u & 63); } } SEAM(9);
+#if MK_REPEAT == 20
+    if (hi - lo > 1) { for (int i = 0; i < 10; ++i) xcd_barrier(bar); }
+#endif
+#if MK_REPEAT == 10
+    if (IN(10)) { F.probe = true; RUN_GEMM(3, WS_S0, WS_WBOUT, DM); F.probe = false; xcd_barrier(bar); }
+#endif
     if (IN(10)) { RUN_GEMM(3, WS_S0, WS_WBOUT, DM); }
 #undef RUN_GEMM
 #undef IN
```
